# Kernel tuning notes

Hardware: AMD Instinct MI355X
Metric: run time of the kernel (lower is better)

The kernel has to match this reference:

```python
"""Hybrid bidirectional encoder block (1 layer) run on two request batches with shared weights.

Inputs:  x_prompt (BATCH, SEQ, D_MODEL), x_sample (DEC_BATCH, DEC_SEQ, D_MODEL),
         mem_prompt (BATCH, N_MEM, D_MODEL), mem_sample (DEC_BATCH, N_MEM, D_MODEL), weights.
Outputs: (y_prompt (BATCH, SEQ, D_MODEL), y_sample (DEC_BATCH, DEC_SEQ, D_MODEL)).

Layer: x + W_out( sum_b sigmoid(g_b(h)) * P_b( mixer_b(h) * silu(gate_b(h)) ) ), h = RMSNorm(x),
branches: A = LongNet dilated sliding-window attention with ALiBi, B = 2-D neighbourhood attention
with learned relative-position bias, M = cross-attention into memory tokens. Final RMSNorm.
"""
import jax, jax.numpy as jnp
from jax import lax
import numpy as np

D_MODEL = 1024
BATCH = 32
SEQ = 2048
DEPTH = 1
DEC_BATCH = 16
DEC_SEQ = 2048

N_MEM = 256
GRID_W = 64
HEAD_DIM = 64
A_GROUPS = ((128, 1), (512, 4), (2048, 16))
A_N_GROUPS = 3
A_HEADS = 8
A_WIDTH = A_HEADS * HEAD_DIM
B_HEADS = 8
B_WIDTH = B_HEADS * HEAD_DIM
NA_ROWS = 8
NA_COLS = 16
NA_Q_COLS = 16
NA_K_COLS = 32
M_HEADS = 4
M_HEAD_DIM = 128
M_WIDTH = M_HEADS * M_HEAD_DIM
N_BRANCH = 3
SPLITS = (A_N_GROUPS * A_WIDTH, A_N_GROUPS * A_WIDTH, A_N_GROUPS * A_WIDTH, A_WIDTH,
          B_WIDTH, B_WIDTH, B_WIDTH, B_WIDTH, M_WIDTH, M_WIDTH, N_BRANCH * D_MODEL)
D_IN = sum(SPLITS)
RMS_EPS = 1e-6
NEG_INF = -1e30


def _rmsnorm(x, g):
    x32 = x.astype(jnp.float32)
    y = x32 * lax.rsqrt(jnp.mean(x32 * x32, axis=-1, keepdims=True) + RMS_EPS)
    return (y * g.astype(jnp.float32)).astype(x.dtype)


def _dilated_group(q, k, v, window, dilation, slopes):
    '''One head group of dilated attention. q,k,v: (B,S,H,dh) f32, slopes (H,).
    Keys at offsets j*dilation, |j| <= window/(2*dilation), gathered by stride.
    Returns row max m (B,S,H), denominator l (B,S,H), unnormalised output o (B,S,H,dh).'''
    b, s, h, dh = q.shape
    reach = window // (2 * dilation)
    L = s // dilation
    nb = -(-L // reach)
    Lp = nb * reach

    def sub(t):
        return t.reshape(b, L, dilation, h, dh).transpose(0, 2, 1, 3, 4)

    qb = jnp.pad(sub(q), ((0, 0), (0, 0), (0, Lp - L), (0, 0), (0, 0))).reshape(b, dilation, nb, reach, h, dh)

    def kv_blocks(t):
        tp = jnp.pad(sub(t), ((0, 0), (0, 0), (reach, Lp - L + reach), (0, 0), (0, 0)))
        tp = tp.reshape(b, dilation, nb + 2, reach, h, dh)
        return jnp.concatenate([tp[:, :, 0:nb], tp[:, :, 1:nb + 1], tp[:, :, 2:nb + 2]], axis=3)

    kb, vb = kv_blocks(k), kv_blocks(v)
    scores = jnp.einsum('bdnqhe,bdnkhe->bhdnqk', qb, kb) * (dh ** -0.5)
    qi = np.arange(reach)[:, None]
    ki = np.arange(3 * reach)[None, :]
    off = ki - reach - qi
    kpos = np.arange(nb)[:, None, None] * reach + ki[None] - reach
    valid = (np.abs(off) <= reach)[None] & (kpos >= 0) & (kpos < L)
    dist = (np.abs(off) * dilation).astype(np.float32)
    alibi = -slopes[:, None, None] * dist
    sc = jnp.where(valid[None, None, None], scores + alibi[None, :, None, None], NEG_INF)
    m = jnp.max(sc, axis=-1, keepdims=True)
    p = jnp.exp(sc - m)
    l = jnp.sum(p, axis=-1)
    o = jnp.einsum('bhdnqk,bdnkhe->bhdnqe', p, vb)

    def unsub(t):
        rest = t.shape[5:]
        t = t.reshape(b, h, dilation, Lp, *rest)[:, :, :, :L]
        t = t.transpose((0, 3, 2, 1) + tuple(range(4, t.ndim)))
        return t.reshape(b, s, h, *rest)

    return unsub(m[..., 0]), unsub(l), unsub(o)


def _dilated_mixer(q, k, v):
    '''q,k,v: (B,S,G,H,dh). Group outputs combined per head slot, weighted by softmax denominators.'''
    n_heads = A_N_GROUPS * A_HEADS
    slopes = jnp.exp2(-8.0 * jnp.arange(1, n_heads + 1, dtype=jnp.float32) / n_heads).reshape(A_N_GROUPS, A_HEADS)
    ms, ls, os_ = [], [], []
    for g, (window, dilation) in enumerate(A_GROUPS):
        m, l, o = _dilated_group(q[:, :, g], k[:, :, g], v[:, :, g], window, dilation, slopes[g])
        ms.append(m); ls.append(l); os_.append(o)
    mm = jnp.stack(ms)
    w = jnp.exp(mm - jnp.max(mm, axis=0, keepdims=True))
    num = jnp.sum(w[..., None] * jnp.stack(os_), axis=0)
    den = jnp.sum(w * jnp.stack(ls), axis=0)
    return num / den[..., None]


def _neighbourhood_attention(q, k, v, rpb):
    '''q,k,v: (B,S,H,dh) f32 on a (ROWS, GRID_W) grid; rpb (H, 2*NA_ROWS-1, 2*NA_COLS-1).
    Each token attends to the clamped min(NA_ROWS,ROWS) x NA_COLS neighbourhood.'''
    b, s, h, dh = q.shape
    rows = s // GRID_W
    wr = min(NA_ROWS, rows)
    n_cb = GRID_W // NA_Q_COLS
    qc = np.arange(GRID_W).reshape(n_cb, NA_Q_COLS)
    sc = np.clip(qc - NA_COLS // 2, 0, GRID_W - NA_COLS)
    kstart = np.minimum(sc[:, 0], GRID_W - NA_K_COLS)
    kc = kstart[:, None] + np.arange(NA_K_COLS)[None]
    dc = kc[:, None, :] - qc[:, :, None]
    col_valid = (kc[:, None, :] >= sc[:, :, None]) & (kc[:, None, :] < sc[:, :, None] + NA_COLS)
    dc_idx = np.clip(dc + NA_COLS - 1, 0, 2 * NA_COLS - 2)
    col_bias = rpb[:, :, dc_idx]
    kg = k.reshape(b, rows, GRID_W, h, dh)
    vg = v.reshape(b, rows, GRID_W, h, dh)
    qrows = q.reshape(b, rows, n_cb, NA_Q_COLS, h, dh).transpose(1, 0, 2, 3, 4, 5)
    scale = dh ** -0.5

    def row_fn(args):
        r, q_r = args
        r0 = jnp.clip(r - wr // 2, 0, rows - wr)
        k_r = lax.dynamic_slice_in_dim(kg, r0, wr, axis=1)[:, :, kc]
        v_r = lax.dynamic_slice_in_dim(vg, r0, wr, axis=1)[:, :, kc]
        scores = jnp.einsum('bcqhe,bwcmhe->bhcqwm', q_r, k_r) * scale
        dr_idx = r0 + jnp.arange(wr) - r + NA_ROWS - 1
        bias = jnp.take(col_bias, dr_idx, axis=1).transpose(0, 2, 3, 1, 4)
        sc_ = jnp.where(col_valid[None, None, :, :, None, :], scores + bias[None], NEG_INF)
        p = jax.nn.softmax(sc_.reshape(b, h, n_cb, NA_Q_COLS, wr * NA_K_COLS), axis=-1)
        p = p.reshape(b, h, n_cb, NA_Q_COLS, wr, NA_K_COLS)
        return jnp.einsum('bhcqwm,bwcmhe->bcqhe', p, v_r)

    out = lax.map(row_fn, (jnp.arange(rows), qrows))
    return out.transpose(1, 0, 2, 3, 4, 5).reshape(b, s, h, dh)


def _memory_attention(q, mk, mv):
    '''q (B,S,Hm,dm), mk/mv (B,N_MEM,Hm,dm) f32; no positional bias (memory is an unordered set).'''
    scores = jnp.einsum('bshe,bnhe->bhsn', q, mk) * (q.shape[-1] ** -0.5)
    p = jax.nn.softmax(scores, axis=-1)
    return jnp.einsum('bhsn,bnhe->bshe', p, mv)


def _layer(x, mem, g_norm, g_mem, w_in, w_mem_kv, rpb, w_pa, w_pb, w_pm, w_out):
    b, s, _ = x.shape
    f32 = jnp.float32
    h = _rmsnorm(x, g_norm)
    proj = h @ w_in
    split_points = np.cumsum(SPLITS)[:-1].tolist()
    aq, ak, av, ag, bq, bk, bv, bg, mq, mg, merge = jnp.split(proj, split_points, axis=-1)

    def heads(t, *hd):
        return t.reshape(b, t.shape[1], *hd).astype(f32)

    a_out = _dilated_mixer(heads(aq, A_N_GROUPS, A_HEADS, HEAD_DIM),
                           heads(ak, A_N_GROUPS, A_HEADS, HEAD_DIM),
                           heads(av, A_N_GROUPS, A_HEADS, HEAD_DIM))
    b_out = _neighbourhood_attention(heads(bq, B_HEADS, HEAD_DIM), heads(bk, B_HEADS, HEAD_DIM),
                                     heads(bv, B_HEADS, HEAD_DIM), rpb.astype(f32))
    mem_h = _rmsnorm(mem, g_mem)
    mk, mv = jnp.split(mem_h @ w_mem_kv, 2, axis=-1)
    m_out = _memory_attention(heads(mq, M_HEADS, M_HEAD_DIM), heads(mk, M_HEADS, M_HEAD_DIM),
                              heads(mv, M_HEADS, M_HEAD_DIM))

    branch_a = (a_out.reshape(b, s, A_WIDTH).astype(x.dtype) * jax.nn.silu(ag)) @ w_pa
    branch_b = (b_out.reshape(b, s, B_WIDTH).astype(x.dtype) * jax.nn.silu(bg)) @ w_pb
    branch_m = (m_out.reshape(b, s, M_WIDTH).astype(x.dtype) * jax.nn.silu(mg)) @ w_pm
    gates = jax.nn.sigmoid(merge).reshape(b, s, N_BRANCH, D_MODEL)
    merged = gates[:, :, 0] * branch_a + gates[:, :, 1] * branch_b + gates[:, :, 2] * branch_m
    return x + merged @ w_out


def setup_inputs(seed: int = 0) -> dict:
    key = jax.random.key(seed)
    ks = jax.random.split(key, 16)
    nrm = jax.random.normal
    f32 = jnp.float32
    return {
        'x_prompt': nrm(ks[0], (BATCH, SEQ, D_MODEL), f32),
        'x_sample': nrm(ks[1], (DEC_BATCH, DEC_SEQ, D_MODEL), f32),
        'mem_prompt': nrm(ks[2], (BATCH, N_MEM, D_MODEL), f32),
        'mem_sample': nrm(ks[3], (DEC_BATCH, N_MEM, D_MODEL), f32),
        'norm_gain': 1.0 + 0.1 * nrm(ks[4], (DEPTH, D_MODEL), f32),
        'mem_norm_gain': 1.0 + 0.1 * nrm(ks[5], (DEPTH, D_MODEL), f32),
        'w_in': nrm(ks[6], (DEPTH, D_MODEL, D_IN), f32) * D_MODEL ** -0.5,
        'w_mem_kv': nrm(ks[7], (DEPTH, D_MODEL, 2 * M_WIDTH), f32) * D_MODEL ** -0.5,
        'rpb': 0.5 * nrm(ks[8], (DEPTH, B_HEADS, 2 * NA_ROWS - 1, 2 * NA_COLS - 1), f32),
        'w_proj_a': nrm(ks[9], (DEPTH, A_WIDTH, D_MODEL), f32) * A_WIDTH ** -0.5,
        'w_proj_b': nrm(ks[10], (DEPTH, B_WIDTH, D_MODEL), f32) * B_WIDTH ** -0.5,
        'w_proj_m': nrm(ks[11], (DEPTH, M_WIDTH, D_MODEL), f32) * M_WIDTH ** -0.5,
        'w_out': nrm(ks[12], (DEPTH, D_MODEL, D_MODEL), f32) * D_MODEL ** -0.5,
        'final_norm_gain': 1.0 + 0.1 * nrm(ks[13], (D_MODEL,), f32),
    }


def reference(x_prompt, x_sample, mem_prompt, mem_sample, norm_gain, mem_norm_gain, w_in, w_mem_kv,
              rpb, w_proj_a, w_proj_b, w_proj_m, w_out, final_norm_gain):
    def trunk(x, mem):
        for i in range(DEPTH):
            x = _layer(x, mem, norm_gain[i], mem_norm_gain[i], w_in[i], w_mem_kv[i], rpb[i],
                       w_proj_a[i], w_proj_b[i], w_proj_m[i], w_out[i])
        return _rmsnorm(x, final_norm_gain)

    y_prompt = trunk(x_prompt, mem_prompt)
    y_sample = trunk(x_sample, mem_sample)
    return (y_prompt, y_sample)
```

## Files before the change

### kernel.hip

```cpp
#include <hip/hip_runtime.h>
#include <hip/hip_cooperative_groups.h>
#include <cstdio>
#include <cstdint>
namespace cg = cooperative_groups;

#define LAS __attribute__((address_space(3)))
#define DI __device__ __forceinline__
typedef unsigned short bf16_t;
typedef short bf16x8 __attribute__((ext_vector_type(8)));
typedef short s16x4 __attribute__((ext_vector_type(4)));
typedef short v4i16_t __attribute__((ext_vector_type(4)));
typedef float f32x4 __attribute__((ext_vector_type(4)));
typedef float f32x16 __attribute__((ext_vector_type(16)));
typedef unsigned u32x4 __attribute__((ext_vector_type(4)));
typedef unsigned u32x2 __attribute__((ext_vector_type(2)));
typedef float f32x2_t __attribute__((ext_vector_type(2)));
typedef __bf16 bf16x2_t __attribute__((ext_vector_type(2)));

constexpr int DM = 1024, SEQ = 2048, NSEQ = 48, NTOK = NSEQ * SEQ, NPROMPT_TOK = 32 * SEQ, NMEM = 256, DIN = 11264;
constexpr int C_AQ = 0, C_AK = 1536, C_AV = 3072, C_AG = 4608, C_BQ = 5120, C_BK = 5632, C_BV = 6144, C_BG = 6656, C_MQ = 7168, C_MG = 7680, C_MERGE = 8192;
constexpr float LOG2E = 1.4426950408889634f;
constexpr float RMS_EPS = 1e-6f;

constexpr size_t OFF_WIN = 0;
constexpr size_t OFF_WKV = OFF_WIN + (size_t)DIN * DM * 2;
constexpr size_t OFF_WP = OFF_WKV + 2097152;
constexpr size_t OFF_WOUT = OFF_WP + 3145728;
constexpr size_t OFF_MEMH = OFF_WOUT + 2097152;
constexpr size_t OFF_MEMKV = OFF_MEMH + (size_t)NSEQ * NMEM * DM * 2;
constexpr size_t OFF_SSQ = OFF_MEMKV + (size_t)NSEQ * NMEM * DM * 2;
constexpr size_t OFF_CTR = OFF_SSQ + (size_t)NTOK * 16 * 4;
constexpr size_t OFF_PCNT = OFF_CTR + 16384;
constexpr size_t OFF_DYN = OFF_PCNT + 384 * 64;
DI constexpr size_t proj_bytes(int ch) { return (size_t)ch * SEQ * DIN * 2; }
DI constexpr size_t merged_bytes(int ch) { return (size_t)ch * SEQ * DM * 2; }
DI constexpr size_t lse_bytes(int ch) { return (size_t)ch * SEQ * 24 * 4; }
DI constexpr size_t hn_bytes(int ch) { return (size_t)ch * SEQ * DM * 2; }
static size_t ws_needed(int ch) { return OFF_DYN + (size_t)ch * SEQ * DM * 2 + (size_t)ch * SEQ * DIN * 2 + (size_t)ch * SEQ * DM * 2 + (size_t)ch * SEQ * 24 * 4; }

#ifndef PROBE
#define PROBE 0
#endif
#ifndef P1_WGM
#define P1_WGM 4
#endif
constexpr int LDS_PHASE = 155648, LDS_BYTES = LDS_PHASE + 64;

struct Args { const float* in[14]; float* out; unsigned char* ws; int ch, nchunk, step_lo, step_hi, coop, pad; };

DI unsigned pk2(float lo, float hi) { f32x2_t v = {lo, hi}; bf16x2_t b = __builtin_convertvector(v, bf16x2_t); return __builtin_bit_cast(unsigned, b); }
DI float bf_lo(unsigned w) { return __uint_as_float(w << 16); }
DI float bf_hi(unsigned w) { return __uint_as_float(w & 0xffff0000u); }
DI float fexp2(float x) { return __builtin_amdgcn_exp2f(x); }
DI float frcp(float x) { return __builtin_amdgcn_rcpf(x); }
DI float sigmoidf_(float x) { return frcp(1.0f + fexp2(-x * LOG2E)); }
DI float siluf_(float x) { return x * sigmoidf_(x); }
DI float wave_sum(float v) {
#pragma unroll
    for (int o = 1; o < 64; o <<= 1) v += __shfl_xor(v, o);
    return v;
}
DI int crow(int r, int hi) { return (r & 3) + 8 * (r >> 2) + 4 * hi; }

namespace pg8 {
constexpr int BM = 256, BK = 64, HALF = 128, HTB = HALF * BK * 2, STAGE_BYTES = 8 * HTB, NXCD = 8, WGM = 8;
DI int lds_byte(int r, int c) { const int st = (r >> 4) * 2 + (c >> 5), rr = r & 15, cc = c & 31, ob = rr * 64 + cc * 2; return st * 1024 + (ob ^ (((ob >> 9) & 1) << 5)); }
DI void stage_rc(int b, int& R, int& C) { const int st = b / 1024, sb = b % 1024, swz = sb ^ (((sb >> 9) & 1) << 5); R = (st >> 1) * 16 + swz / 64; C = (st & 1) * 32 + (swz % 64) / 2; }
DI int perm32(int rho) { const int n = rho >> 4, i = rho & 15; return 8 * (i >> 2) + 4 * n + (i & 3); }

struct Unit { int pm, pn, z; };
struct Gemm { const bf16_t* A; const bf16_t* Bt; int K, lda, ldb, a0, a1, a2; size_t zB; };

struct StaticOrder {
    int nM, nN, nwg, G, c, nz, wgm;
    DI void init(int M, int N, int nz_, int G_, int c_, int wgm_ = WGM) { nM = M / BM; nN = N / BM; nwg = nM * nN; G = G_; c = c_; nz = nz_; wgm = wgm_; }
    DI bool next(int i, Unit& u) const {
        const int it = i / nz; u.z = i - it * nz;
        const long L = (long)it * G + c; if (L >= nwg) return false;
        int wgid = (int)L; { const int q = nwg / NXCD, r = nwg % NXCD, xcd = wgid % NXCD, off = wgid / NXCD; wgid = (xcd < r ? xcd * (q + 1) : r * (q + 1) + (xcd - r) * q) + off; }
        const int nig = wgm * nN, gid = wgid / nig, fm = gid * wgm, gsz = (nM - fm) < wgm ? (nM - fm) : wgm;
        u.pm = fm + ((wgid % nig) % gsz); u.pn = (wgid % nig) / gsz; return true;
    }
};

struct EpiBf16 {
    static constexpr bool PERM = true;
    bf16_t* O; int ldc;
    DI void operator()(f32x4 (&acc)[2][2][4][2], const Unit& u, int wr, int wc, int fr, int fq) const {
        const int row0 = u.pm * BM + wr * 64 + fr; const int col0 = u.pn * BM + wc * 32 + 8 * fq;
#pragma unroll
        for (int ai = 0; ai < 2; ++ai)
#pragma unroll
            for (int m = 0; m < 4; ++m) { bf16_t* rowp = O + (size_t)(row0 + ai * HALF + m * 16) * ldc + col0;
#pragma unroll
                for (int bj = 0; bj < 2; ++bj) { const f32x4 v0 = acc[ai][bj][m][0], v1 = acc[ai][bj][m][1];
                    u32x4 w; w.x = pk2(v0[0], v0[1]); w.y = pk2(v0[2], v0[3]); w.z = pk2(v1[0], v1[1]); w.w = pk2(v1[2], v1[3]);
                    *(u32x4*)(rowp + bj * HALF) = w; } }
    }
};
struct EpiGate {
    static constexpr bool PERM = true;
    const bf16_t* proj; bf16_t* merged;
    DI void operator()(f32x4 (&acc)[2][2][4][2], const Unit& u, int wr, int wc, int fr, int fq) const {
        const int row0 = u.pm * BM + wr * 64 + fr; const int col0 = u.pn * BM + wc * 32 + 8 * fq;
        const bool rmw = (u.z != 0);
#pragma unroll
        for (int ai = 0; ai < 2; ++ai) {
            u32x4 gw[4][2], ov[4][2];
#pragma unroll
            for (int m = 0; m < 4; ++m)
#pragma unroll
                for (int bj = 0; bj < 2; ++bj) { const size_t row = (size_t)(row0 + ai * HALF + m * 16); const int col = col0 + bj * HALF;
                    gw[m][bj] = *(const u32x4*)(proj + row * DIN + C_MERGE + u.z * DM + col);
                    ov[m][bj] = rmw ? *(const u32x4*)(merged + row * DM + col) : (u32x4){0u, 0u, 0u, 0u}; }
            asm volatile("" ::: "memory");
#pragma unroll
            for (int m = 0; m < 4; ++m)
#pragma unroll
                for (int bj = 0; bj < 2; ++bj) { const size_t row = (size_t)(row0 + ai * HALF + m * 16); const int col = col0 + bj * HALF;
                    const f32x4 v0 = acc[ai][bj][m][0], v1 = acc[ai][bj][m][1]; const u32x4 g = gw[m][bj], o = ov[m][bj];
                    const float r0 = sigmoidf_(bf_lo(g.x)) * v0[0] + bf_lo(o.x), r1 = sigmoidf_(bf_hi(g.x)) * v0[1] + bf_hi(o.x), r2 = sigmoidf_(bf_lo(g.y)) * v0[2] + bf_lo(o.y), r3 = sigmoidf_(bf_hi(g.y)) * v0[3] + bf_hi(o.y);
                    const float r4 = sigmoidf_(bf_lo(g.z)) * v1[0] + bf_lo(o.z), r5 = sigmoidf_(bf_hi(g.z)) * v1[1] + bf_hi(o.z), r6 = sigmoidf_(bf_lo(g.w)) * v1[2] + bf_lo(o.w), r7 = sigmoidf_(bf_hi(g.w)) * v1[3] + bf_hi(o.w);
                    u32x4 w; w.x = pk2(r0, r1); w.y = pk2(r2, r3); w.z = pk2(r4, r5); w.w = pk2(r6, r7);
                    *(u32x4*)(merged + row * DM + col) = w; }
        }
    }
};
struct EpiOut {
    static constexpr bool PERM = true;
    const float* xp; const float* xs; float* out; float* xbuf; unsigned* cnt; const float* gain; int tok0; LAS unsigned char* lds_x;
    DI void operator()(f32x4 (&acc)[2][2][4][2], const Unit& u, int wr, int wc, int fr, int fq) const {
        const int row0 = u.pm * BM + wr * 64 + fr; const int col0 = u.pn * BM + wc * 32 + 8 * fq;
        const int tg0 = tok0 + row0;
        const float* xb = (tg0 < NPROMPT_TOK) ? xp + (size_t)tg0 * DM : xs + (size_t)(tg0 - NPROMPT_TOK) * DM;
        LAS float* part = (LAS float*)lds_x;
        LAS float* scl = (LAS float*)(lds_x + 4096);
        volatile LAS unsigned* flag = (volatile LAS unsigned*)(lds_x + 4096 + 1024);
#pragma unroll
        for (int ai = 0; ai < 2; ++ai) {
            f32x4 xv[4][2][2];
#pragma unroll
            for (int m = 0; m < 4; ++m)
#pragma unroll
                for (int bj = 0; bj < 2; ++bj) { const float* xr = xb + (size_t)(ai * HALF + m * 16) * DM + col0 + bj * HALF;
                    xv[m][bj][0] = *(const f32x4*)xr; xv[m][bj][1] = *(const f32x4*)(xr + 4); }
            asm volatile("" ::: "memory");
#pragma unroll
            for (int m = 0; m < 4; ++m) { float sq = 0.f;
#pragma unroll
                for (int bj = 0; bj < 2; ++bj) {
                    const f32x4 y0 = xv[m][bj][0] + acc[ai][bj][m][0], y1 = xv[m][bj][1] + acc[ai][bj][m][1];
                    sq += (y0[0] * y0[0] + y0[1] * y0[1]) + (y0[2] * y0[2] + y0[3] * y0[3]) + (y1[0] * y1[0] + y1[1] * y1[1]) + (y1[2] * y1[2] + y1[3] * y1[3]);
                    acc[ai][bj][m][0] = y0; acc[ai][bj][m][1] = y1; }
                sq += __shfl_xor(sq, 16); sq += __shfl_xor(sq, 32);
                if (fq == 0) part[(ai * HALF + wr * 64 + m * 16 + fr) * 4 + wc] = sq; }
        }
        __syncthreads();
        const int tid = threadIdx.x; const int panel = (tok0 >> 8) + u.pm;
        if (tid < 256) { const float t4 = (part[tid * 4] + part[tid * 4 + 1]) + (part[tid * 4 + 2] + part[tid * 4 + 3]);
            __hip_atomic_store(xbuf + ((size_t)(tok0 + u.pm * BM + tid)) * 4 + u.pn, t4, __ATOMIC_RELAXED, __HIP_MEMORY_SCOPE_AGENT); }
        asm volatile("s_waitcnt vmcnt(0)" ::: "memory");
        __syncthreads();
        if (tid < 64) {
            if (tid == 0) __hip_atomic_fetch_add(cnt + 16 * panel, 1u, __ATOMIC_RELAXED, __HIP_MEMORY_SCOPE_AGENT);
            unsigned sp = 0;
            while ((unsigned)__builtin_amdgcn_readfirstlane(__hip_atomic_load(cnt + 16 * panel, __ATOMIC_RELAXED, __HIP_MEMORY_SCOPE_AGENT)) < 4u) { __builtin_amdgcn_s_sleep(2); if (++sp > (1u << 22)) break; }
            if (tid == 0) flag[0] = 1u;
        }
        __syncthreads();
        if (tid < 256) { const float* xp4 = xbuf + ((size_t)(tok0 + u.pm * BM + tid)) * 4;
            const float a = __hip_atomic_load(xp4, __ATOMIC_RELAXED, __HIP_MEMORY_SCOPE_AGENT), b = __hip_atomic_load(xp4 + 1, __ATOMIC_RELAXED, __HIP_MEMORY_SCOPE_AGENT);
            const float c = __hip_atomic_load(xp4 + 2, __ATOMIC_RELAXED, __HIP_MEMORY_SCOPE_AGENT), d = __hip_atomic_load(xp4 + 3, __ATOMIC_RELAXED, __HIP_MEMORY_SCOPE_AGENT);
            scl[tid] = __builtin_amdgcn_rsqf(((a + b) + (c + d)) * (1.0f / DM) + RMS_EPS); }
        __syncthreads();
        f32x4 gv[2][2];
#pragma unroll
        for (int bj = 0; bj < 2; ++bj) { gv[bj][0] = *(const f32x4*)(gain + col0 + bj * HALF); gv[bj][1] = *(const f32x4*)(gain + col0 + bj * HALF + 4); }
#pragma unroll
        for (int ai = 0; ai < 2; ++ai)
#pragma unroll
            for (int m = 0; m < 4; ++m) { const int rl = ai * HALF + wr * 64 + m * 16 + fr; const float sc = scl[rl];
                float* orow = out + (size_t)(tok0 + u.pm * BM + rl) * DM;
#pragma unroll
                for (int bj = 0; bj < 2; ++bj) { const int col = col0 + bj * HALF;
                    *(f32x4*)(orow + col) = acc[ai][bj][m][0] * sc * gv[bj][0]; *(f32x4*)(orow + col + 4) = acc[ai][bj][m][1] * sc * gv[bj][1]; } }
        __syncthreads();
    }
};

template <class Epi, class Sched>
DI void gemm_phase(LAS unsigned char* lds, const Gemm g, const Sched& S, const Epi& E, const int tid) {
    const int wid = __builtin_amdgcn_readfirstlane(tid >> 6), lane = tid & 63, wr = wid >> 2, wc = wid & 3, fr = lane & 15, fq = lane >> 4;
    const int K = g.K, nt = K / BK;
    unsigned voffA[2], voffB[2];
#pragma unroll
    for (int i = 0; i < 2; ++i) { int R, C; stage_rc(tid * 16 + i * 8192, R, C); const int Rb = Epi::PERM ? ((R & ~31) + perm32(R & 31)) : R;
        voffA[i] = (unsigned)(R * g.lda + C) * 2u; voffB[i] = (unsigned)(Rb * g.ldb + C) * 2u; }
    const size_t kstep = (size_t)(BK * 2);
    const size_t hstepA = (size_t)HALF * g.lda * 2, hstepB = (size_t)HALF * g.ldb * 2;
    const size_t tstepA = 2 * hstepA, tstepB = 2 * hstepB;
    const unsigned ldsw = (unsigned)wid * 1024u;
    const int aoff = lds_byte(wr * 64 + fr, fq * 8), boff = lds_byte(wc * 32 + fr, fq * 8);
#define PG8_SA(b, h) (((b) * 2 + (h)) * HTB)
#define PG8_SB(b, h) ((4 + (b) * 2 + (h)) * HTB)
#define PG8_STAGE(bufoff, gbase, voff) do { _Pragma("unroll") for (int _i = 0; _i < 2; ++_i) \
        __builtin_amdgcn_global_load_lds((const unsigned*)((const char*)(gbase) + (voff)[_i]), (LAS unsigned*)(lds + (bufoff) + ldsw + _i * 8192), 16, 0, 0); } while (0)
#define PG8_LDA(dst, b, h) do { _Pragma("unroll") for (int m = 0; m < 4; ++m) _Pragma("unroll") for (int k = 0; k < 2; ++k) dst[m][k] = *(const LAS bf16x8*)(lds + PG8_SA(b, h) + aoff + m * 2048 + k * 1024); } while (0)
#define PG8_LDB(dst, b, h) do { _Pragma("unroll") for (int n = 0; n < 2; ++n) _Pragma("unroll") for (int k = 0; k < 2; ++k) dst[n][k] = *(const LAS bf16x8*)(lds + PG8_SB(b, h) + boff + n * 2048 + k * 1024); } while (0)
#define PG8_MMA(ai, bj, At, Bt) do { __builtin_amdgcn_s_setprio(1); _Pragma("unroll") for (int m = 0; m < 4; ++m) _Pragma("unroll") for (int n = 0; n < 2; ++n) _Pragma("unroll") for (int k = 0; k < 2; ++k) \
        acc[ai][bj][m][n] = __builtin_amdgcn_mfma_f32_16x16x32_bf16(Bt[n][k], At[m][k], acc[ai][bj][m][n], 0, 0, 0); __builtin_amdgcn_s_setprio(0); } while (0)
#define PG8_WAIT_V(n) asm volatile("s_waitcnt vmcnt(" #n ")" ::: "memory")
#define PG8_WAIT_L(n) asm volatile("s_waitcnt lgkmcnt(" #n ")" ::: "memory")
#define PG8_BAR __builtin_amdgcn_s_barrier()
#define PG8_SCHED __builtin_amdgcn_sched_barrier(0)
#define PG8_APTR(u) ((const char*)g.A + (size_t)((u).z == 0 ? g.a0 : ((u).z == 1 ? g.a1 : g.a2)) * 2 + (size_t)(u).pm * tstepA)
#define PG8_BPTR(u) ((const char*)g.Bt + (size_t)(u).z * g.zB * 2 + (size_t)(u).pn * tstepB)
    Unit cur, nxt; int ui = 0;
    if (!S.next(0, cur)) return;
    f32x4 acc[2][2][4][2];
#pragma unroll
    for (int a = 0; a < 2; ++a)
#pragma unroll
        for (int b = 0; b < 2; ++b)
#pragma unroll
            for (int m = 0; m < 4; ++m)
#pragma unroll
                for (int n = 0; n < 2; ++n) acc[a][b][m][n] = (f32x4){0.f, 0.f, 0.f, 0.f};
    bf16x8 At[4][2], B0[2][2], B1[2][2];
    const char* cA = PG8_APTR(cur); const char* cB = PG8_BPTR(cur);
    PG8_STAGE(PG8_SB(0, 0), cB, voffB); PG8_STAGE(PG8_SB(0, 1), cB + hstepB, voffB); PG8_STAGE(PG8_SA(0, 0), cA, voffA); PG8_STAGE(PG8_SA(0, 1), cA + hstepA, voffA);
    if (wr == 1) PG8_BAR;
    PG8_WAIT_V(2); PG8_BAR;
    PG8_STAGE(PG8_SB(1, 0), cB + kstep, voffB); PG8_STAGE(PG8_SA(1, 0), cA + kstep, voffA); PG8_STAGE(PG8_SB(1, 1), cB + hstepB + kstep, voffB);
    PG8_WAIT_V(6); PG8_BAR;
    for (;;) {
        const bool has_next = S.next(ui + 1, nxt);
        const char* nA = has_next ? PG8_APTR(nxt) : cA; const char* nB = has_next ? PG8_BPTR(nxt) : cB;
        for (int t = 0; t < nt; t += 2) {
            const bool last = (t == nt - 2);
            const char* a1 = cA + (size_t)(t + 1) * kstep;
            const char* a2 = last ? nA : cA + (size_t)(t + 2) * kstep; const char* b2 = last ? nB : cB + (size_t)(t + 2) * kstep;
            const char* a3 = a2 + kstep; const char* b3 = b2 + kstep;
            PG8_LDB(B0, 0, 0); PG8_LDB(B1, 0, 1); PG8_SCHED; PG8_LDA(At, 0, 0); PG8_STAGE(PG8_SA(1, 1), a1 + hstepA, voffA);
            PG8_WAIT_V(8); PG8_WAIT_L(0); PG8_BAR; PG8_MMA(0, 0, At, B0); PG8_MMA(0, 1, At, B1); PG8_BAR; PG8_SCHED;
            PG8_LDA(At, 0, 1); PG8_STAGE(PG8_SB(0, 0), b2, voffB); PG8_STAGE(PG8_SB(0, 1), b2 + hstepB, voffB); PG8_STAGE(PG8_SA(0, 0), a2, voffA);
            PG8_WAIT_V(8); PG8_WAIT_L(0); PG8_BAR; PG8_MMA(1, 0, At, B0); PG8_MMA(1, 1, At, B1); PG8_BAR; PG8_SCHED;
            PG8_LDB(B0, 1, 0); PG8_LDB(B1, 1, 1); PG8_SCHED; PG8_LDA(At, 1, 0); PG8_STAGE(PG8_SA(0, 1), a2 + hstepA, voffA);
            PG8_WAIT_V(8); PG8_WAIT_L(0); PG8_BAR; PG8_MMA(0, 0, At, B0); PG8_MMA(0, 1, At, B1); PG8_BAR; PG8_SCHED;
            PG8_LDA(At, 1, 1); PG8_STAGE(PG8_SB(1, 0), b3, voffB); PG8_STAGE(PG8_SB(1, 1), b3 + hstepB, voffB); PG8_STAGE(PG8_SA(1, 0), a3, voffA);
            PG8_WAIT_V(8); PG8_WAIT_L(0); PG8_BAR; PG8_MMA(1, 0, At, B0); PG8_MMA(1, 1, At, B1); PG8_BAR; PG8_SCHED;
        }
        if (wr == 0) PG8_BAR;
        E(acc, cur, wr, wc, fr, fq);
        if (!has_next) break;
#pragma unroll
        for (int a = 0; a < 2; ++a)
#pragma unroll
            for (int b = 0; b < 2; ++b)
#pragma unroll
                for (int m = 0; m < 4; ++m)
#pragma unroll
                    for (int n = 0; n < 2; ++n) acc[a][b][m][n] = (f32x4){0.f, 0.f, 0.f, 0.f};
        cur = nxt; cA = nA; cB = nB; ++ui;
        if (wr == 1) PG8_BAR;
    }
    PG8_WAIT_V(0);
    PG8_BAR;
#undef PG8_SA
#undef PG8_SB
#undef PG8_STAGE
#undef PG8_LDA
#undef PG8_LDB
#undef PG8_MMA
#undef PG8_WAIT_V
#undef PG8_WAIT_L
#undef PG8_BAR
#undef PG8_SCHED
#undef PG8_APTR
#undef PG8_BPTR
}
}

#define MFMA32(a, b, c) __builtin_amdgcn_mfma_f32_32x32x16_bf16((a), (b), (c), 0, 0, 0)
DI s16x4 vtr(LAS unsigned char* p) { return __builtin_bit_cast(s16x4, __builtin_amdgcn_ds_read_tr16_b64_v4i16((LAS v4i16_t*)p)); }

template <int D, class MaskT>
DI void tile_compute(const LAS unsigned char* krd, LAS unsigned char* vrd, const bf16x8 (&qf)[D / 16], const MaskT& maskt, f32x16 (&o)[D / 32], float& m, float& l) {
    constexpr int NKS = D / 16, NDB = D / 32;
    typedef float f32x8_t __attribute__((ext_vector_type(8)));
    f32x16 s;
#pragma unroll
    for (int i = 0; i < 16; ++i) s[i] = 0.f;
#pragma unroll
    for (int ks = 0; ks < NKS; ++ks) { const bf16x8 kf = *(const LAS bf16x8*)(krd + ks * 32); s = MFMA32(kf, qf[ks], s); }
    maskt(s);
    float mx = fmaxf(fmaxf(s[0], s[1]), s[2]);
    mx = fmaxf(fmaxf(mx, s[3]), s[4]); mx = fmaxf(fmaxf(mx, s[5]), s[6]); mx = fmaxf(fmaxf(mx, s[7]), s[8]); mx = fmaxf(fmaxf(mx, s[9]), s[10]);
    mx = fmaxf(fmaxf(mx, s[11]), s[12]); mx = fmaxf(fmaxf(mx, s[13]), s[14]); mx = fmaxf(mx, s[15]);
    mx = fmaxf(mx, __shfl_xor(mx, 32));
    const float mn = fmaxf(m, mx);
    if (__builtin_amdgcn_ballot_w64(mn > m) != 0ull) {
        const float alpha = fexp2(m - mn); l *= alpha;
#pragma unroll
        for (int d = 0; d < NDB; ++d) o[d] = o[d] * alpha;
    }
    m = mn;
    s = s - mn;
#pragma unroll
    for (int i = 0; i < 16; ++i) s[i] = fexp2(s[i]);
    { const f32x8_t a8 = s.lo + s.hi; const f32x4 a4 = a8.lo + a8.hi; l += (a4[0] + a4[1]) + (a4[2] + a4[3]); }
    u32x4 p0, p1;
    p0.x = pk2(s[0], s[1]); p0.y = pk2(s[2], s[3]); p0.z = pk2(s[4], s[5]); p0.w = pk2(s[6], s[7]);
    p1.x = pk2(s[8], s[9]); p1.y = pk2(s[10], s[11]); p1.z = pk2(s[12], s[13]); p1.w = pk2(s[14], s[15]);
    const bf16x8 pb0 = __builtin_bit_cast(bf16x8, p0), pb1 = __builtin_bit_cast(bf16x8, p1);
#pragma unroll
    for (int d = 0; d < NDB; ++d) {
        const s16x4 a0 = vtr(vrd + d * 2048), a1 = vtr(vrd + d * 2048 + 8 * 64);
        const s16x4 b0 = vtr(vrd + d * 2048 + 16 * 64), b1 = vtr(vrd + d * 2048 + 24 * 64);
        const bf16x8 va0 = __builtin_shufflevector(a0, a1, 0, 1, 2, 3, 4, 5, 6, 7), va1 = __builtin_shufflevector(b0, b1, 0, 1, 2, 3, 4, 5, 6, 7);
        o[d] = MFMA32(va0, pb0, o[d]);
        o[d] = MFMA32(va1, pb1, o[d]);
    }
}

template <int D, class MaskA, class MaskB>
DI void tile_compute2(const LAS unsigned char* krdA, LAS unsigned char* vrdA, const LAS unsigned char* krdB, LAS unsigned char* vrdB, const bf16x8 (&qf)[D / 16],
                      const MaskA& maskA, const MaskB& maskB, f32x16 (&o)[D / 32], float& m, float& l) {
    constexpr int NKS = D / 16, NDB = D / 32;
    typedef float f32x8_t __attribute__((ext_vector_type(8)));
    f32x16 sa, sb;
#pragma unroll
    for (int i = 0; i < 16; ++i) { sa[i] = 0.f; sb[i] = 0.f; }
#pragma unroll
    for (int ks = 0; ks < NKS; ++ks) { const bf16x8 ka = *(const LAS bf16x8*)(krdA + ks * 32), kb = *(const LAS bf16x8*)(krdB + ks * 32);
        sa = MFMA32(ka, qf[ks], sa); sb = MFMA32(kb, qf[ks], sb); }
    maskA(sa); maskB(sb);
    float mx = fmaxf(fmaxf(sa[0], sa[1]), sa[2]);
#pragma unroll
    for (int i = 3; i < 15; i += 2) mx = fmaxf(fmaxf(mx, sa[i]), sa[i + 1]);
    mx = fmaxf(fmaxf(mx, sa[15]), sb[0]);
#pragma unroll
    for (int i = 1; i < 15; i += 2) mx = fmaxf(fmaxf(mx, sb[i]), sb[i + 1]);
    mx = fmaxf(mx, sb[15]);
    mx = fmaxf(mx, __shfl_xor(mx, 32));
    const float mn = fmaxf(m, mx);
    if (__builtin_amdgcn_ballot_w64(mn > m) != 0ull) {
        const float alpha = fexp2(m - mn); l *= alpha;
#pragma unroll
        for (int d = 0; d < NDB; ++d) o[d] = o[d] * alpha;
    }
    m = mn;
    sa = sa - mn; sb = sb - mn;
#pragma unroll
    for (int i = 0; i < 16; ++i) { sa[i] = fexp2(sa[i]); sb[i] = fexp2(sb[i]); }
    { const f32x16 t = sa + sb; const f32x8_t a8 = t.lo + t.hi; const f32x4 a4 = a8.lo + a8.hi; l += (a4[0] + a4[1]) + (a4[2] + a4[3]); }
    u32x4 p0, p1, p2, p3;
    p0.x = pk2(sa[0], sa[1]); p0.y = pk2(sa[2], sa[3]); p0.z = pk2(sa[4], sa[5]); p0.w = pk2(sa[6], sa[7]);
    p1.x = pk2(sa[8], sa[9]); p1.y = pk2(sa[10], sa[11]); p1.z = pk2(sa[12], sa[13]); p1.w = pk2(sa[14], sa[15]);
    p2.x = pk2(sb[0], sb[1]); p2.y = pk2(sb[2], sb[3]); p2.z = pk2(sb[4], sb[5]); p2.w = pk2(sb[6], sb[7]);
    p3.x = pk2(sb[8], sb[9]); p3.y = pk2(sb[10], sb[11]); p3.z = pk2(sb[12], sb[13]); p3.w = pk2(sb[14], sb[15]);
    const bf16x8 pa0 = __builtin_bit_cast(bf16x8, p0), pa1 = __builtin_bit_cast(bf16x8, p1), pb0 = __builtin_bit_cast(bf16x8, p2), pb1 = __builtin_bit_cast(bf16x8, p3);
#pragma unroll
    for (int d = 0; d < NDB; ++d) {
        const s16x4 a0 = vtr(vrdA + d * 2048), a1 = vtr(vrdA + d * 2048 + 8 * 64), a2 = vtr(vrdA + d * 2048 + 16 * 64), a3 = vtr(vrdA + d * 2048 + 24 * 64);
        const s16x4 b0 = vtr(vrdB + d * 2048), b1 = vtr(vrdB + d * 2048 + 8 * 64), b2 = vtr(vrdB + d * 2048 + 16 * 64), b3 = vtr(vrdB + d * 2048 + 24 * 64);
        o[d] = MFMA32(__builtin_shufflevector(a0, a1, 0, 1, 2, 3, 4, 5, 6, 7), pa0, o[d]);
        o[d] = MFMA32(__builtin_shufflevector(a2, a3, 0, 1, 2, 3, 4, 5, 6, 7), pa1, o[d]);
        o[d] = MFMA32(__builtin_shufflevector(b0, b1, 0, 1, 2, 3, 4, 5, 6, 7), pb0, o[d]);
        o[d] = MFMA32(__builtin_shufflevector(b2, b3, 0, 1, 2, 3, 4, 5, 6, 7), pb1, o[d]);
    }
}

template <int D, class KTok, class MaskF>
DI void attn_run(const bf16_t* qp, const bf16_t* kbase, const bf16_t* vbase, size_t pitch, int ntiles, const KTok& ktok, const MaskF& maskf,
                 LAS unsigned char* vimg, f32x16 (&o)[D / 32], float& m_out, float& l_out, const int lane) {
    const int r = lane & 31, hi = lane >> 5;
    constexpr int NKS = D / 16, NDB = D / 32, CPR = D / 8, RPI = 64 / CPR, NI = 32 / RPI, KSTR = D * 2 + 16;
    LAS unsigned char* kimg = vimg + D * 64;
    bf16x8 qf[NKS];
#pragma unroll
    for (int ks = 0; ks < NKS; ++ks) qf[ks] = *(const bf16x8*)(qp + 16 * ks + 8 * hi);
#pragma unroll
    for (int d = 0; d < NDB; ++d)
#pragma unroll
        for (int i = 0; i < 16; ++i) o[d][i] = 0.f;
    float m = -1e30f, l = 0.f;
    const int vkey = lane / CPR, vc = lane % CPR;
    LAS unsigned char* vwr = vimg + (vc >> 2) * 2048 + vkey * 64 + (vc & 3) * 16;
    LAS unsigned char* kwr = kimg + vkey * KSTR + vc * 16;
    const LAS unsigned char* krd = kimg + r * KSTR + hi * 16;
    const int dgrp = (lane >> 4) & 1, tq = (lane & 15) >> 2, tp = lane & 3;
    LAS unsigned char* vrd = vimg + (4 * hi + tq) * 64 + (16 * dgrp + 4 * tp) * 2;
    u32x4 kk[3][NI], vv[3][NI];
#define AR_LOAD(J, T) do { const int _t = ((T) < ntiles) ? (T) : (ntiles - 1); _Pragma("unroll") for (int i = 0; i < NI; ++i) { \
        const size_t ro = (size_t)ktok(_t, i * RPI + vkey) * pitch + 8 * vc; kk[J][i] = *(const u32x4*)(kbase + ro); vv[J][i] = *(const u32x4*)(vbase + ro); } } while (0)
#define AR_STEP(J, T) do { _Pragma("unroll") for (int i = 0; i < NI; ++i) { *(LAS u32x4*)(kwr + i * RPI * KSTR) = kk[J][i]; *(LAS u32x4*)(vwr + i * RPI * 64) = vv[J][i]; } \
        asm volatile("" ::: "memory"); AR_LOAD(J, (T) + 3); \
        { const int _tt = (T); tile_compute<D>(krd, vrd, qf, [&](f32x16& s) { maskf(_tt, s); }, o, m, l); } asm volatile("" ::: "memory"); } while (0)
    AR_LOAD(0, 0); AR_LOAD(1, 1); AR_LOAD(2, 2);
    for (int t = 0; t < ntiles; t += 3) {
        AR_STEP(0, t);
        if (t + 1 < ntiles) AR_STEP(1, t + 1);
        if (t + 2 < ntiles) AR_STEP(2, t + 2);
    }
#undef AR_LOAD
#undef AR_STEP
    m_out = m; l_out = l + __shfl_xor(l, 32);
}

struct Ctx {
    const float* in[14]; float* out; unsigned char* ws;
    bf16_t *win_t, *wkv_t, *wp_t, *wout_t, *hn, *memh, *memkv, *proj, *merged; float *ssq, *lse;
    int ch, G, tid, bid;
};

DI void unit_M(const Ctx& X, int chunk, int u, LAS unsigned char* vimg, int dry) {
    const int lane = X.tid & 63, r = lane & 31, hi = lane >> 5;
    const int seq = u >> 8, rem = u & 255, h = rem >> 6, tile = rem & 63;
    const int tok = seq * SEQ + tile * 32 + r;
    bf16_t* prow = X.proj + (size_t)tok * DIN;
    const int gseq = chunk * X.ch + seq;
    const bf16_t* kb = X.memkv + (size_t)gseq * NMEM * DM + h * 128;
    f32x16 o[4]; float m, l;
    const float c1 = 0.08838834764831845f * LOG2E;
    attn_run<128>(prow + C_MQ + h * 128, kb, kb + 512, (size_t)DM, 8,
                  [](int t, int kk) { return t * 32 + kk; },
                  [c1](int, f32x16& s) {
#pragma unroll
                      for (int i = 0; i < 16; ++i) s[i] *= c1; },
                  vimg, o, m, l, lane);
    const float inv = frcp(l);
#pragma unroll
    for (int d = 0; d < 4; ++d)
#pragma unroll
        for (int gq = 0; gq < 4; ++gq) {
            const int d0 = 32 * d + 8 * gq + 4 * hi;
            const u32x2 gt = *(const u32x2*)(prow + C_MG + h * 128 + d0);
            u32x2 w; w.x = pk2(o[d][4 * gq] * inv * siluf_(bf_lo(gt.x)), o[d][4 * gq + 1] * inv * siluf_(bf_hi(gt.x)));
            w.y = pk2(o[d][4 * gq + 2] * inv * siluf_(bf_lo(gt.y)), o[d][4 * gq + 3] * inv * siluf_(bf_hi(gt.y)));
            *(u32x2*)(dry ? X.merged + (size_t)tok * DM + h * 128 + d0 : prow + C_MQ + h * 128 + d0) = w;
        }
}

DI void unit_B(const Ctx& X, int u, LAS unsigned char* vimg, const LAS float* rpb_lds, int dry) {
    const int lane = X.tid & 63, r = lane & 31, hi = lane >> 5;
    const int seq = u >> 9, rem = u & 511, h = rem >> 6, pt = rem & 63, rp = pt >> 2, cb = pt & 3;
    const int qr = 2 * rp + (r >> 4), qc = 16 * cb + (r & 15);
    const int tok = seq * SEQ + qr * 64 + qc;
    bf16_t* prow = X.proj + (size_t)tok * DIN;
    const int ra = 2 * rp - 4, rb = 2 * rp + 1 - 4;
    const int krlo = ra < 0 ? 0 : (ra > 24 ? 24 : ra), krhi = (rb < 0 ? 0 : (rb > 24 ? 24 : rb)) + 7;
    const int sc0 = 16 * cb - 8; const int kstart0 = sc0 < 0 ? 0 : (sc0 > 48 ? 48 : sc0); const int kstart = kstart0 > 32 ? 32 : kstart0;
    const int r0q = (qr - 4) < 0 ? 0 : ((qr - 4) > 24 ? 24 : (qr - 4));
    const int scq = (qc - 8) < 0 ? 0 : ((qc - 8) > 48 ? 48 : (qc - 8));
    const int lo = scq - kstart;
    const float fl = (float)(4 * hi - lo) - 7.5f;
    const int dcb = kstart - qc + 15 + 16 + 4 * hi;
    const LAS float* rp_h = rpb_lds + h * (15 * 64);
    const bf16_t* kb = X.proj + (size_t)seq * SEQ * DIN + C_BK + h * 64;
    const float c1 = 0.125f * LOG2E;
    f32x16 o[2]; float m, l;
#if PROBE == 8
    const size_t bpitch = dry ? (size_t)64 : (size_t)DIN;
#else
    const size_t bpitch = DIN;
#endif
#if PROBE == 9
    const int bnt = dry ? 1 : (krhi - krlo + 1);
#else
    const int bnt = krhi - krlo + 1;
#endif
    attn_run<64>(prow + C_BQ + h * 64, kb, kb + (C_BV - C_BK), bpitch, bnt,
                 [krlo, kstart](int t, int kk) { return (krlo + t) * 64 + kstart + kk; },
                 [=](int t, f32x16& s) {
                     const int kr = krlo + t; const bool rowok = (kr >= r0q) && (kr <= r0q + 7);
                     int dr = kr - qr + 7; dr = dr < 0 ? 0 : (dr > 14 ? 14 : dr);
                     const volatile LAS float* bp = rp_h + dr * 64 + dcb;
                     const float flt = rowok ? fl : 1e9f;
#define BEL(i, CF) { const float b = bp[CF]; const float tt = (float)(CF) + flt; s[i] = (fabsf(tt) <= 7.5f) ? fmaf(s[i], c1, b) : -1e30f; }
                     BEL(0, 0) BEL(1, 1) BEL(2, 2) BEL(3, 3) BEL(4, 8) BEL(5, 9) BEL(6, 10) BEL(7, 11) BEL(8, 16) BEL(9, 17) BEL(10, 18) BEL(11, 19) BEL(12, 24) BEL(13, 25) BEL(14, 26) BEL(15, 27)
#undef BEL
                 },
                 vimg, o, m, l, lane);
    const float inv = frcp(l);
#pragma unroll
    for (int d = 0; d < 2; ++d)
#pragma unroll
        for (int gq = 0; gq < 4; ++gq) {
            const int d0 = 32 * d + 8 * gq + 4 * hi;
            const u32x2 gt = *(const u32x2*)(prow + C_BG + h * 64 + d0);
            u32x2 w; w.x = pk2(o[d][4 * gq] * inv * siluf_(bf_lo(gt.x)), o[d][4 * gq + 1] * inv * siluf_(bf_hi(gt.x)));
            w.y = pk2(o[d][4 * gq + 2] * inv * siluf_(bf_lo(gt.y)), o[d][4 * gq + 3] * inv * siluf_(bf_hi(gt.y)));
            *(u32x2*)(dry ? X.merged + (size_t)tok * DM + 512 + h * 64 + d0 : prow + C_BQ + h * 64 + d0) = w;
        }
}

DI void unit_A(const Ctx& X, int u, LAS unsigned char* vimg, int dry) {
    const int lane = X.tid & 63, r = lane & 31, hi = lane >> 5;
    const int seq = u / 1536, rem = u - seq * 1536, g = rem >> 9, rem2 = rem & 511, h = rem2 >> 6, tt = rem2 & 63;
    const int sh = 2 * g, tpr = 64 >> sh, res = tt / tpr, tl = tt - res * tpr;
    const int tok = seq * SEQ + (((32 * tl + r) << sh) + res);
    bf16_t* prow = X.proj + (size_t)tok * DIN;
    const int jt0 = (tl - 2) < 0 ? 0 : (tl - 2), jt1 = (tl + 2) > (tpr - 1) ? (tpr - 1) : (tl + 2);
    const float slope = fexp2(-(float)(g * 8 + h + 1) * (1.0f / 3.0f));
    const float c1 = 0.125f * LOG2E, c2 = slope * (float)(1 << sh) * LOG2E;
    const bf16_t* kb = X.proj + ((size_t)seq * SEQ + res) * DIN + C_AK + g * 512 + h * 64;
    f32x16 o[2]; float m, l;
    attn_run<64>(prow + C_AQ + g * 512 + h * 64, kb, kb + (C_AV - C_AK), (size_t)DIN, jt1 - jt0 + 1,
                 [jt0, sh](int t, int kk) { return (32 * (jt0 + t) + kk) << sh; },
                 [=](int t, f32x16& s) {
                     const int base = 32 * (jt0 + t - tl) - r;
#pragma unroll
                     for (int i = 0; i < 16; ++i) { const int off = base + crow(i, hi); const int ao = off < 0 ? -off : off;
                         s[i] = (ao <= 64) ? (s[i] * c1 - c2 * (float)ao) : -1e30f; } },
                 vimg, o, m, l, lane);
    const float inv = frcp(l);
#pragma unroll
    for (int d = 0; d < 2; ++d)
#pragma unroll
        for (int gq = 0; gq < 4; ++gq) {
            const int d0 = 32 * d + 8 * gq + 4 * hi;
            u32x2 w; w.x = pk2(o[d][4 * gq] * inv, o[d][4 * gq + 1] * inv); w.y = pk2(o[d][4 * gq + 2] * inv, o[d][4 * gq + 3] * inv);
            *(u32x2*)(dry ? X.merged + (size_t)tok * DM + ((g * 512 + h * 64 + d0) & 1023) : prow + C_AQ + g * 512 + h * 64 + d0) = w;
        }
    if (hi == 0) X.lse[(size_t)tok * 24 + g * 8 + h] = m + __builtin_amdgcn_logf(l);
}

DI void rms_rows(const float* __restrict__ src, const float* __restrict__ gain, bf16_t* dst, int nrows, int gw, int nw, int tid) {
    const int lane = tid & 63;
    f32x4 gv[4];
#pragma unroll
    for (int i = 0; i < 4; ++i) gv[i] = *(const f32x4*)(gain + i * 256 + lane * 4);
    for (int row = gw; row < nrows; row += nw) {
        const float* p = src + (size_t)row * DM; f32x4 v[4]; float ss = 0.f;
#pragma unroll
        for (int i = 0; i < 4; ++i) { v[i] = *(const f32x4*)(p + i * 256 + lane * 4); ss += (v[i][0] * v[i][0] + v[i][1] * v[i][1]) + (v[i][2] * v[i][2] + v[i][3] * v[i][3]); }
        ss = wave_sum(ss);
        const float sc = __builtin_amdgcn_rsqf(ss * (1.0f / DM) + RMS_EPS);
#pragma unroll
        for (int i = 0; i < 4; ++i) { u32x2 w; w.x = pk2(v[i][0] * sc * gv[i][0], v[i][1] * sc * gv[i][1]); w.y = pk2(v[i][2] * sc * gv[i][2], v[i][3] * sc * gv[i][3]);
            *(u32x2*)(dst + (size_t)row * DM + i * 256 + lane * 4) = w; }
    }
}

DI void rms_tokens(const float* __restrict__ xp, const float* __restrict__ xs, const float* __restrict__ gain, bf16_t* dst, int tok0, int nrows, int gw, int nw, int tid, int split = NPROMPT_TOK) {
    const int lane = tid & 63;
    f32x4 gv[4];
#pragma unroll
    for (int i = 0; i < 4; ++i) gv[i] = *(const f32x4*)(gain + i * 256 + lane * 4);
    for (int row0 = gw; row0 < nrows; row0 += 4 * nw) {
        f32x4 v[4][4];
#pragma unroll
        for (int u = 0; u < 4; ++u) { const int row = (row0 + u * nw < nrows) ? row0 + u * nw : row0; const int tg = tok0 + row;
            const float* p = (tg < split) ? xp + (size_t)tg * DM : xs + (size_t)(tg - split) * DM;
#pragma unroll
            for (int i = 0; i < 4; ++i) v[u][i] = *(const f32x4*)(p + i * 256 + lane * 4); }
#pragma unroll
        for (int u = 0; u < 4; ++u) { const int row = row0 + u * nw; float ss = 0.f;
#pragma unroll
            for (int i = 0; i < 4; ++i) ss += (v[u][i][0] * v[u][i][0] + v[u][i][1] * v[u][i][1]) + (v[u][i][2] * v[u][i][2] + v[u][i][3] * v[u][i][3]);
            ss = wave_sum(ss);
            const float sc = __builtin_amdgcn_rsqf(ss * (1.0f / DM) + RMS_EPS);
            if (row < nrows) {
#pragma unroll
                for (int i = 0; i < 4; ++i) { u32x2 w; w.x = pk2(v[u][i][0] * sc * gv[i][0], v[u][i][1] * sc * gv[i][1]); w.y = pk2(v[u][i][2] * sc * gv[i][2], v[u][i][3] * sc * gv[i][3]);
                    *(u32x2*)(dst + (size_t)row * DM + i * 256 + lane * 4) = w; } } }
    }
}

DI void transpose_tiles(const float* __restrict__ W, int K, int N, bf16_t* WT, LAS float* tile, int bid, int nb, int tid) {
    const int tn = N / 64, ntile = (K / 64) * tn;
    for (int t = bid; t < ntile; t += nb) {
        const int k0 = (t / tn) * 64, n0 = (t % tn) * 64;
#pragma unroll
        for (int i = 0; i < 2; ++i) { const int kk = (tid >> 4) + 32 * i, n4 = (tid & 15) * 4;
            const f32x4 v = *(const f32x4*)(W + (size_t)(k0 + kk) * N + n0 + n4);
            tile[kk * 65 + n4] = v[0]; tile[kk * 65 + n4 + 1] = v[1]; tile[kk * 65 + n4 + 2] = v[2]; tile[kk * 65 + n4 + 3] = v[3]; }
        __syncthreads();
        { const int n = tid >> 3, kc = (tid & 7) * 8;
          u32x4 w; w.x = pk2(tile[(kc + 0) * 65 + n], tile[(kc + 1) * 65 + n]); w.y = pk2(tile[(kc + 2) * 65 + n], tile[(kc + 3) * 65 + n]);
          w.z = pk2(tile[(kc + 4) * 65 + n], tile[(kc + 5) * 65 + n]); w.w = pk2(tile[(kc + 6) * 65 + n], tile[(kc + 7) * 65 + n]);
          *(u32x4*)(WT + (size_t)(n0 + n) * K + k0 + kc) = w; }
        __syncthreads();
    }
}

DI void phase_p0(const Ctx& X, LAS unsigned char* lds) {
    const int tid = X.tid; const int wave = __builtin_amdgcn_readfirstlane(tid >> 6);
    const int gw = X.bid * 8 + wave, nw = X.G * 8, bid = X.bid, nb = X.G;
    LAS float* tile = (LAS float*)lds;
    transpose_tiles(X.in[6], DM, DIN, X.win_t, tile, bid, nb, tid);
    transpose_tiles(X.in[7], DM, DM, X.wkv_t, tile, (bid + 64) % nb, nb, tid);
    transpose_tiles(X.in[9], 512, DM, X.wp_t, tile, (bid + 128) % nb, nb, tid);
    transpose_tiles(X.in[10], 512, DM, X.wp_t + 1024 * 512, tile, (bid + 160) % nb, nb, tid);
    transpose_tiles(X.in[11], 512, DM, X.wp_t + 2 * 1024 * 512, tile, (bid + 192) % nb, nb, tid);
    transpose_tiles(X.in[12], DM, DM, X.wout_t, tile, (bid + 224) % nb, nb, tid);
    rms_tokens(X.in[0], X.in[1], X.in[4], X.hn, 0, X.ch * SEQ, gw, nw, tid);
    rms_tokens(X.in[2], X.in[3], X.in[5], X.memh, 0, NSEQ * NMEM, gw, nw, tid, 32 * NMEM);
}

constexpr int A_SLOT = 8704;
struct AUnit { int seq, g, h, blk; };
DI AUnit a_decode(int ub) { AUnit a; a.seq = ub / 192; const int rem = ub - a.seq * 192; a.g = rem >> 6; a.h = (rem & 63) >> 3; a.blk = rem & 7; return a; }
DI void a_issue(const Ctx& X, const AUnit& a, int wave, int lkv, int lkey, int lc, int r, int hi, u32x4 (&L)[12], bf16x8 (&qn)[4]) {
    const int sh = 2 * a.g, T = 64 >> sh;
    const bf16_t* base = X.proj + (size_t)a.seq * SEQ * DIN + (lkv ? C_AV : C_AK) + a.g * 512 + a.h * 64 + 8 * lc;
    const int res01 = (a.g == 0) ? 0 : (a.blk >> 1), qt0 = (a.g == 0) ? 8 * a.blk : 8 * (a.blk & 1);
#pragma unroll
    for (int j = 0; j < 12; ++j) {
        int res_j, kt_j; bool valid;
        if (a.g < 2) { res_j = res01; kt_j = qt0 - 2 + j; valid = (kt_j >= 0) && (kt_j < T); }
        else { res_j = 2 * a.blk + (j >> 2); kt_j = j & 3; valid = (j < 8); }
        if (valid) L[j] = *(const u32x4*)(base + (size_t)(((32 * kt_j + lkey) << sh) + res_j) * DIN);
        else L[j] = (u32x4){0u, 0u, 0u, 0u};
    }
    const int res_w = (a.g < 2) ? res01 : 2 * a.blk + (wave >> 2), qt_w = (a.g < 2) ? qt0 + wave : (wave & 3);
    const bf16_t* qp = X.proj + ((size_t)a.seq * SEQ + (((32 * qt_w + r) << sh) + res_w)) * DIN + C_AQ + a.g * 512 + a.h * 64;
#pragma unroll
    for (int ks = 0; ks < 4; ++ks) qn[ks] = *(const bf16x8*)(qp + 16 * ks + 8 * hi);
}
DI void a_block_phase(const Ctx& X, LAS unsigned char* lds) {
    const int tid = X.tid, lane = tid & 63, wave = __builtin_amdgcn_readfirstlane(tid >> 6), r = lane & 31, hi = lane >> 5;
    LAS unsigned char* slots = lds + 16384;
    const int nunits = X.ch * 192;
    const int lkv = tid >> 8, lkey = (tid >> 3) & 31, lc = tid & 7;
    const int lwoff = lkv ? ((lc >> 2) * 2048 + lkey * 64 + (lc & 3) * 16) : (4096 + lkey * 144 + lc * 16);
    const int dgrp = (lane >> 4) & 1, tq = (lane & 15) >> 2, tp = lane & 3;
    const int vrd_off = (4 * hi + tq) * 64 + (16 * dgrp + 4 * tp) * 2, krd_off = 4096 + r * 144 + hi * 16;
    u32x4 L[12]; bf16x8 qn[4];
    int ub = X.bid;
    if (ub < nunits) { const AUnit a = a_decode(ub); a_issue(X, a, wave, lkv, lkey, lc, r, hi, L, qn); }
    while (ub < nunits) {
        const AUnit a = a_decode(ub);
        __syncthreads();
#pragma unroll
        for (int j = 0; j < 12; ++j) *(LAS u32x4*)(slots + j * A_SLOT + lwoff) = L[j];
        bf16x8 qf[4];
#pragma unroll
        for (int ks = 0; ks < 4; ++ks) qf[ks] = qn[ks];
        __syncthreads();
        const int ubn = ub + X.G;
        if (ubn < nunits) { const AUnit an = a_decode(ubn); a_issue(X, an, wave, lkv, lkey, lc, r, hi, L, qn); }
        const int sh = 2 * a.g, T = 64 >> sh;
        const int res01 = (a.g == 0) ? 0 : (a.blk >> 1), qt0 = (a.g == 0) ? 8 * a.blk : 8 * (a.blk & 1);
        const int res_w = (a.g < 2) ? res01 : 2 * a.blk + (wave >> 2), qt_w = (a.g < 2) ? qt0 + wave : (wave & 3);
        const int ktbase = (a.g < 2) ? qt0 - 2 : -4 * (wave >> 2);
        const int kt0 = (qt_w - 2) < 0 ? 0 : (qt_w - 2), kt1 = (qt_w + 2) > (T - 1) ? (T - 1) : (qt_w + 2);
        const float slope = fexp2(-(float)(a.g * 8 + a.h + 1) * (1.0f / 3.0f));
        const float c1 = 0.125f * LOG2E, c2 = slope * (float)(1 << sh) * LOG2E;
        f32x16 o[2]; float m = -1e30f, l = 0.f;
#pragma unroll
        for (int d = 0; d < 2; ++d)
#pragma unroll
            for (int i = 0; i < 16; ++i) o[d][i] = 0.f;
        const float dl = (float)(4 * hi - r);
        const f32x16 cfv = {0.f, 1.f, 2.f, 3.f, 8.f, 9.f, 10.f, 11.f, 16.f, 17.f, 18.f, 19.f, 24.f, 25.f, 26.f, 27.f};
        for (int kt = kt0; kt <= kt1; ++kt) {
            LAS unsigned char* sl = slots + (kt - ktbase) * A_SLOT;
            const int dlt = kt - qt_w;
            if (dlt == 0) {
                tile_compute<64>(sl + krd_off, sl + vrd_off, qf, [=](f32x16& s) {
                    const f32x16 dv = cfv + dl;
#pragma unroll
                    for (int i = 0; i < 16; ++i) s[i] = fmaf(s[i], c1, -c2 * fabsf(dv[i])); }, o, m, l);
            } else {
                const float B = (dlt > 0) ? -c2 : c2, A = -c2 * 32.f * (float)(dlt > 0 ? dlt : -dlt) + B * dl;
                const bool edge = (dlt == 2) || (dlt == -2);
                const float thr = edge ? -c2 * 64.5f : -3e38f;
                tile_compute<64>(sl + krd_off, sl + vrd_off, qf, [=](f32x16& s) {
                    const f32x16 bias = cfv * B + A;
                    s = s * c1 + bias;
                    if (edge) {
#pragma unroll
                        for (int i = 0; i < 16; ++i) s[i] = (bias[i] >= thr) ? s[i] : -1e30f; } }, o, m, l);
            }
        }
        l += __shfl_xor(l, 32);
        const float inv = frcp(l);
        const int tok = a.seq * SEQ + (((32 * qt_w + r) << sh) + res_w);
        bf16_t* prow = X.proj + (size_t)tok * DIN + C_AQ + a.g * 512 + a.h * 64;
#pragma unroll
        for (int d = 0; d < 2; ++d)
#pragma unroll
            for (int gq = 0; gq < 4; ++gq) {
                const int d0 = 32 * d + 8 * gq + 4 * hi;
                u32x2 w; w.x = pk2(o[d][4 * gq] * inv, o[d][4 * gq + 1] * inv); w.y = pk2(o[d][4 * gq + 2] * inv, o[d][4 * gq + 3] * inv);
                *(u32x2*)(prow + d0) = w;
            }
        if (hi == 0) X.lse[(size_t)tok * 24 + a.g * 8 + a.h] = m + __builtin_amdgcn_logf(l);
        ub = ubn;
    }
    __syncthreads();
}

constexpr int M_SLOT = 16896;
DI void m_block_phase(const Ctx& X, int chunk, LAS unsigned char* lds) {
    const int tid = X.tid, lane = tid & 63, wave = __builtin_amdgcn_readfirstlane(tid >> 6), r = lane & 31, hi = lane >> 5;
    LAS unsigned char* slots = lds + 16384;
    const int nunits = X.ch * 16;
    const int lkey = tid >> 4, lc = tid & 15;
    const int kwoff = 8192 + lkey * 272 + lc * 16, vwoff = (lc >> 2) * 2048 + lkey * 64 + (lc & 3) * 16;
    const int dgrp = (lane >> 4) & 1, tq = (lane & 15) >> 2, tp = lane & 3;
    const int vrd_off = (4 * hi + tq) * 64 + (16 * dgrp + 4 * tp) * 2, krd_off = 8192 + r * 272 + hi * 16;
    const float c1 = 0.08838834764831845f * LOG2E;
    for (int um = X.bid; um < nunits; um += X.G) {
        const int seq = um >> 4, h = (um >> 2) & 3, pair = um & 3;
        const int gseq = chunk * X.ch + seq;
        const bf16_t* kb = X.memkv + (size_t)gseq * NMEM * DM + h * 128 + 8 * lc;
        __syncthreads();
        {
            u32x4 LK[8], LV[8];
#pragma unroll
            for (int j = 0; j < 8; ++j) { const bf16_t* p = kb + (size_t)(32 * j + lkey) * DM; LK[j] = *(const u32x4*)p; LV[j] = *(const u32x4*)(p + 512); }
#pragma unroll
            for (int j = 0; j < 8; ++j) { *(LAS u32x4*)(slots + j * M_SLOT + kwoff) = LK[j]; *(LAS u32x4*)(slots + j * M_SLOT + vwoff) = LV[j]; }
        }
        __syncthreads();
        for (int rep = 0; rep < 2; ++rep) {
            const int tok = seq * SEQ + ((2 * pair + rep) * 8 + wave) * 32 + r;
            bf16_t* prow = X.proj + (size_t)tok * DIN;
            bf16x8 qf[8];
#pragma unroll
            for (int ks = 0; ks < 8; ++ks) qf[ks] = *(const bf16x8*)(prow + C_MQ + h * 128 + 16 * ks + 8 * hi);
            f32x16 o[4]; float m = -1e30f, l = 0.f;
#pragma unroll
            for (int d = 0; d < 4; ++d)
#pragma unroll
                for (int i = 0; i < 16; ++i) o[d][i] = 0.f;
            for (int t = 0; t < 8; t += 2) {
                LAS unsigned char* sa_ = slots + t * M_SLOT; LAS unsigned char* sb_ = sa_ + M_SLOT;
                tile_compute2<128>(sa_ + krd_off, sa_ + vrd_off, sb_ + krd_off, sb_ + vrd_off, qf, [c1](f32x16& s) { s = s * c1; }, [c1](f32x16& s) { s = s * c1; }, o, m, l);
            }
            l += __shfl_xor(l, 32);
            const float inv = frcp(l);
#pragma unroll
            for (int d = 0; d < 4; ++d)
#pragma unroll
                for (int gq = 0; gq < 4; ++gq) {
                    const int d0 = 32 * d + 8 * gq + 4 * hi;
                    const u32x2 gt = *(const u32x2*)(prow + C_MG + h * 128 + d0);
                    u32x2 w; w.x = pk2(o[d][4 * gq] * inv * siluf_(bf_lo(gt.x)), o[d][4 * gq + 1] * inv * siluf_(bf_hi(gt.x)));
                    w.y = pk2(o[d][4 * gq + 2] * inv * siluf_(bf_lo(gt.y)), o[d][4 * gq + 3] * inv * siluf_(bf_hi(gt.y)));
                    *(u32x2*)(prow + C_MQ + h * 128 + d0) = w;
                }
        }
    }
    __syncthreads();
}

struct BUnit { int seq, h, rp, cb, krlo, nt, kstart; };
DI BUnit b_decode(int u) {
    BUnit b; b.seq = u >> 9; const int rem = u & 511; b.h = rem >> 6; const int pt = rem & 63; b.rp = pt >> 2; b.cb = pt & 3;
    const int ra = 2 * b.rp - 4, rb = 2 * b.rp - 3;
    b.krlo = ra < 0 ? 0 : (ra > 24 ? 24 : ra); const int krhi = (rb < 0 ? 0 : (rb > 24 ? 24 : rb)) + 7; b.nt = krhi - b.krlo + 1;
    const int sc0 = 16 * b.cb - 8; const int k0 = sc0 < 0 ? 0 : (sc0 > 48 ? 48 : sc0); b.kstart = k0 > 32 ? 32 : k0;
    return b;
}
DI void b_stream_phase(const Ctx& X, LAS unsigned char* vimg, const LAS float* rpb_lds, int gw, int nw, int nB) {
    const int lane = X.tid & 63, r = lane & 31, hi = lane >> 5;
    constexpr int KSTR = 144;
    LAS unsigned char* kimg = vimg + 4096;
    const int vkey = lane >> 3, vc = lane & 7;
    LAS unsigned char* vwr = vimg + (vc >> 2) * 2048 + vkey * 64 + (vc & 3) * 16;
    LAS unsigned char* kwr = kimg + vkey * KSTR + vc * 16;
    const LAS unsigned char* krd = kimg + r * KSTR + hi * 16;
    const int dgrp = (lane >> 4) & 1, tq = (lane & 15) >> 2, tp = lane & 3;
    LAS unsigned char* vrd = vimg + (4 * hi + tq) * 64 + (16 * dgrp + 4 * tp) * 2;
    const float c1 = 0.125f * LOG2E;
    int u = gw; if (u >= nB) return;
    BUnit cu = b_decode(u);
    int pu = u, ptile = 0; BUnit pb = cu;
    u32x4 kk[2][4], vv[2][4];
#define B_PF(J) do { if (pu < nB) { const bf16_t* _kb = X.proj + ((size_t)pb.seq * SEQ + (pb.krlo + ptile) * 64 + pb.kstart + vkey) * DIN + C_BK + pb.h * 64 + 8 * vc; \
        _Pragma("unroll") for (int i = 0; i < 4; ++i) { kk[J][i] = *(const u32x4*)(_kb + (size_t)(8 * i) * DIN); vv[J][i] = *(const u32x4*)(_kb + (size_t)(8 * i) * DIN + (C_BV - C_BK)); } \
        if (++ptile == pb.nt) { pu += nw; ptile = 0; if (pu < nB) pb = b_decode(pu); } } } while (0)
    B_PF(0); B_PF(1);
    bf16x8 qf[4], qn[4]; u32x2 gg[8];
    int qr, qc, dcb; float fl;
#define B_LANE(b) do { qr = 2 * (b).rp + (r >> 4); qc = 16 * (b).cb + (r & 15); \
        const int _scq = (qc - 8) < 0 ? 0 : ((qc - 8) > 48 ? 48 : (qc - 8)); fl = (float)(4 * hi - (_scq - (b).kstart)) - 7.5f; dcb = (b).kstart - qc + 31 + 4 * hi; } while (0)
#define B_PROW(b) (X.proj + ((size_t)(b).seq * SEQ + qr * 64 + qc) * DIN)
#define B_Q(b, Q) do { const int _qr = 2 * (b).rp + (r >> 4), _qc = 16 * (b).cb + (r & 15); const bf16_t* _p = X.proj + ((size_t)(b).seq * SEQ + _qr * 64 + _qc) * DIN; \
        _Pragma("unroll") for (int ks = 0; ks < 4; ++ks) Q[ks] = *(const bf16x8*)(_p + C_BQ + (b).h * 64 + 16 * ks + 8 * hi); } while (0)
#define B_G(b) do { _Pragma("unroll") for (int d = 0; d < 2; ++d) _Pragma("unroll") for (int gq = 0; gq < 4; ++gq) gg[d * 4 + gq] = *(const u32x2*)(B_PROW(b) + C_BG + (b).h * 64 + 32 * d + 8 * gq + 4 * hi); } while (0)
    B_LANE(cu); B_Q(cu, qf); B_G(cu);
    { const int nu = u + nw; if (nu < nB) { const BUnit nb = b_decode(nu); B_Q(nb, qn); } }
    f32x16 o[2]; float m = -1e30f, l = 0.f; int t = 0;
#pragma unroll
    for (int d = 0; d < 2; ++d)
#pragma unroll
        for (int i = 0; i < 16; ++i) o[d][i] = 0.f;
    bool done = false;
#define B_STEP(J) do { \
        _Pragma("unroll") for (int i = 0; i < 4; ++i) { *(LAS u32x4*)(kwr + i * 8 * KSTR) = kk[J][i]; *(LAS u32x4*)(vwr + i * 8 * 64) = vv[J][i]; } \
        asm volatile("" ::: "memory"); \
        B_PF(J); \
        { const int kr = cu.krlo + t; const int r0q = (qr - 4) < 0 ? 0 : ((qr - 4) > 24 ? 24 : (qr - 4)); const bool rowok = (kr >= r0q) && (kr <= r0q + 7); int dr = kr - qr + 7; dr = dr < 0 ? 0 : (dr > 14 ? 14 : dr); \
          const LAS float* bp = rpb_lds + cu.h * (15 * 64) + dr * 64 + dcb; const float flt = rowok ? fl : 1e9f; \
          f32x16 bb; BLD(0, 0) BLD(1, 1) BLD(2, 2) BLD(3, 3) BLD(4, 8) BLD(5, 9) BLD(6, 10) BLD(7, 11) BLD(8, 16) BLD(9, 17) BLD(10, 18) BLD(11, 19) BLD(12, 24) BLD(13, 25) BLD(14, 26) BLD(15, 27) \
          asm volatile("" : "+v"(bb)); \
          tile_compute<64>(krd, vrd, qf, [=](f32x16& s) { \
              BEL(0, 0) BEL(1, 1) BEL(2, 2) BEL(3, 3) BEL(4, 8) BEL(5, 9) BEL(6, 10) BEL(7, 11) BEL(8, 16) BEL(9, 17) BEL(10, 18) BEL(11, 19) BEL(12, 24) BEL(13, 25) BEL(14, 26) BEL(15, 27) }, o, m, l); } \
        asm volatile("" ::: "memory"); \
        if (++t == cu.nt) { \
            l += __shfl_xor(l, 32); const float inv = frcp(l); bf16_t* prow = B_PROW(cu); \
            _Pragma("unroll") for (int d = 0; d < 2; ++d) _Pragma("unroll") for (int gq = 0; gq < 4; ++gq) { const u32x2 gt = gg[d * 4 + gq]; u32x2 w; \
                w.x = pk2(o[d][4 * gq] * inv * siluf_(bf_lo(gt.x)), o[d][4 * gq + 1] * inv * siluf_(bf_hi(gt.x))); \
                w.y = pk2(o[d][4 * gq + 2] * inv * siluf_(bf_lo(gt.y)), o[d][4 * gq + 3] * inv * siluf_(bf_hi(gt.y))); \
                *(u32x2*)(prow + C_BQ + cu.h * 64 + 32 * d + 8 * gq + 4 * hi) = w; } \
            u += nw; \
            if (u >= nB) done = true; \
            else { cu = b_decode(u); B_LANE(cu); \
                _Pragma("unroll") for (int ks = 0; ks < 4; ++ks) qf[ks] = qn[ks]; \
                B_G(cu); \
                { const int nu = u + nw; if (nu < nB) { const BUnit nb = b_decode(nu); B_Q(nb, qn); } } \
                m = -1e30f; l = 0.f; t = 0; \
                _Pragma("unroll") for (int d = 0; d < 2; ++d) _Pragma("unroll") for (int i = 0; i < 16; ++i) o[d][i] = 0.f; } } } while (0)
#define BLD(i, CF) bb[i] = bp[CF];
#define BEL(i, CF) { const float tt = (float)(CF) + flt; s[i] = (fabsf(tt) <= 7.5f) ? fmaf(s[i], c1, bb[i]) : -1e30f; }
    for (;;) {
        B_STEP(0); if (done) break;
        B_STEP(1); if (done) break;
    }
#undef BEL
#undef BLD
#undef B_STEP
#undef B_Q
#undef B_G
#undef B_LANE
#undef B_PROW
#undef B_PF
}

DI void phase_attn(const Ctx& X0, int chunk, LAS unsigned char* lds, int dry) {
    Ctx X = X0; X.bid = (X0.G % 8 == 0) ? (X0.bid % 8) * (X0.G / 8) + X0.bid / 8 : X0.bid;
    const int tid = X.tid, wave = __builtin_amdgcn_readfirstlane(tid >> 6);
    LAS float* rp = (LAS float*)lds;
    for (int i = tid; i < 8 * 15 * 64; i += 512) { const int col = i & 63, hr = i >> 6;
        rp[i] = (col >= 16 && col <= 46) ? X.in[8][hr * 31 + (col - 16)] * LOG2E : 0.f; }
    __syncthreads();
    LAS unsigned char* vimg = lds + 32768 + wave * 8704;
    const int gw = X.bid * 8 + wave, nw = X.G * 8;
    const int nB = X.ch * 512;
    b_stream_phase(X, vimg, rp, gw, nw, nB);
    __syncthreads();
    { Ctx X2 = X; int t2 = X.tid; asm volatile("" : "+v"(t2)); X2.tid = t2; m_block_phase(X2, chunk, lds); }
    { Ctx X3 = X; int t3 = X.tid; asm volatile("" : "+v"(t3)); X3.tid = t3; a_block_phase(X3, lds); }
    __syncthreads();
}

DI void phase_combine(const Ctx& X, int chunk, int nchunk) {
    const int lane = X.tid & 63, wave = __builtin_amdgcn_readfirstlane(X.tid >> 6);
    const int gw = X.bid * 8 + wave, nw = X.G * 8, ntok = X.ch * SEQ;
    const int h = lane >> 3;
    for (int t0 = gw; t0 < ntok; t0 += 4 * nw) {
        u32x4 a[4], b[4], c[4], gt[4]; float l0[4], l1[4], l2[4];
#pragma unroll
        for (int u = 0; u < 4; ++u) { const int t = (t0 + u * nw < ntok) ? t0 + u * nw : t0; const bf16_t* prow = X.proj + (size_t)t * DIN;
            l0[u] = X.lse[(size_t)t * 24 + h]; l1[u] = X.lse[(size_t)t * 24 + 8 + h]; l2[u] = X.lse[(size_t)t * 24 + 16 + h];
            a[u] = *(const u32x4*)(prow + 8 * lane); b[u] = *(const u32x4*)(prow + 512 + 8 * lane); c[u] = *(const u32x4*)(prow + 1024 + 8 * lane);
            gt[u] = *(const u32x4*)(prow + C_AG + 8 * lane); }
#pragma unroll
        for (int u = 0; u < 4; ++u) { const int t = t0 + u * nw;
            const float mx = fmaxf(l0[u], fmaxf(l1[u], l2[u]));
            float w0 = fexp2(l0[u] - mx), w1 = fexp2(l1[u] - mx), w2 = fexp2(l2[u] - mx);
            const float inv = frcp(w0 + w1 + w2); w0 *= inv; w1 *= inv; w2 *= inv;
            u32x4 w;
#define CMB(f) pk2((w0 * bf_lo(a[u].f) + w1 * bf_lo(b[u].f) + w2 * bf_lo(c[u].f)) * siluf_(bf_lo(gt[u].f)), (w0 * bf_hi(a[u].f) + w1 * bf_hi(b[u].f) + w2 * bf_hi(c[u].f)) * siluf_(bf_hi(gt[u].f)))
            w.x = CMB(x); w.y = CMB(y); w.z = CMB(z); w.w = CMB(w);
#undef CMB
            if (t < ntok) *(u32x4*)(X.proj + (size_t)t * DIN + 8 * lane) = w; }
    }
    if (chunk + 1 < nchunk) rms_tokens(X.in[0], X.in[1], X.in[4], X.hn, (chunk + 1) * ntok, ntok, gw, nw, X.tid);
}

#define XB_TMO      128
#define XB_XCNT(j)  (256  + 64 * (j))
#define XB_XSUB(j)  (1280 + 64 * (j))
#define XB_XGEN(j)  (2304 + 64 * (j))
#define XB_TOP      3328
#define XB_TOPGEN   3392
#define XCD_BAR_WORDS 3456
#define XB_SPIN_CAP (1u << 20)
DI unsigned xb_ld(unsigned* p) { return __hip_atomic_load(p, __ATOMIC_RELAXED, __HIP_MEMORY_SCOPE_AGENT); }
DI unsigned xb_add(unsigned* p, unsigned v) { return __hip_atomic_fetch_add(p, v, __ATOMIC_RELAXED, __HIP_MEMORY_SCOPE_AGENT); }
DI unsigned xb_xcc_id() { return (unsigned)__builtin_amdgcn_s_getreg((3 << 11) | 20) & 0xFu; }
#define XB_SPIN(cond, bar) do { unsigned _sp = 0; while (cond) { __builtin_amdgcn_s_sleep(1); \
    if ((++_sp & 255u) == 0u) { if (xb_ld(&(bar)[XB_TMO])) break; if (_sp > XB_SPIN_CAP) { atomicAdd(&(bar)[XB_TMO], 1u); break; } } } } while (0)
DI void xcd_barrier_complete(unsigned* bar, unsigned x, unsigned& nloc, unsigned& nx) {
    const unsigned G = gridDim.x;
    unsigned sum, cnt, mine, sp = 0u;
    for (;;) {
        sum = 0u; cnt = 0u; mine = 0u;
#pragma unroll
        for (unsigned j = 0; j < 16; ++j) { const unsigned c = xb_ld(&bar[XB_XCNT(j)]); sum += c; cnt += (c > 0u) ? 1u : 0u; mine = (j == x) ? c : mine; }
        if (sum == G) break;
        __builtin_amdgcn_s_sleep(1);
        if ((++sp & 255u) == 0u) { if (xb_ld(&bar[XB_TMO])) break; if (sp > XB_SPIN_CAP) { atomicAdd(&bar[XB_TMO], 1u); break; } }
    }
    nloc = mine > 0u ? mine : 1u; nx = cnt > 0u ? cnt : 1u;
}
DI void xcd_barrier(unsigned* bar, volatile LAS unsigned* st) {
    asm volatile("s_waitcnt vmcnt(0)" ::: "memory");
    __syncthreads();
    if (threadIdx.x == 0) {
        __builtin_amdgcn_s_waitcnt(0);
        const unsigned x = xb_xcc_id();
        unsigned nloc = st[0], nx = st[1];
        if (nloc == 0u) { xcd_barrier_complete(bar, x, nloc, nx); st[0] = nloc; st[1] = nx; }
        const unsigned old = xb_add(&bar[XB_XSUB(x)], 1u);
        const unsigned gen = old / nloc;
        if (old + 1u == (gen + 1u) * nloc) {
            __builtin_amdgcn_fence(__ATOMIC_RELEASE, "agent");
            asm volatile("s_waitcnt vmcnt(0)" ::: "memory");
            const unsigned og = xb_add(&bar[XB_TOP], 1u);
            const unsigned tg = og / nx;
            if (og + 1u == (tg + 1u) * nx) xb_add(&bar[XB_TOPGEN], 1u);
            else XB_SPIN(xb_ld(&bar[XB_TOPGEN]) == tg, bar);
            __builtin_amdgcn_fence(__ATOMIC_ACQUIRE, "agent");
            xb_add(&bar[XB_XGEN(x)], 1u);
            asm volatile("s_waitcnt vmcnt(0)" ::: "memory");
        } else {
            XB_SPIN(xb_ld(&bar[XB_XGEN(x)]) == gen, bar);
            __builtin_amdgcn_fence(__ATOMIC_ACQUIRE, "agent");
            asm volatile("s_waitcnt vmcnt(0)" ::: "memory");
        }
    }
    __syncthreads();
}

__global__ void __launch_bounds__(512, 2) mega(Args a) {
    extern __shared__ __attribute__((aligned(16))) unsigned char lds_raw[];
    LAS unsigned char* lds = (LAS unsigned char*)lds_raw;
    typedef const Args __attribute__((address_space(4))) * KArgP;
    KArgP ap0 = (KArgP)__builtin_amdgcn_kernarg_segment_ptr();
    const int step_lo = ap0->step_lo, step_hi = ap0->step_hi;
    volatile LAS unsigned* bst = (volatile LAS unsigned*)(lds + LDS_PHASE);
    if (threadIdx.x == 0) { bst[0] = 0u; bst[1] = 0u; }
    __syncthreads();
    for (int step = step_lo; step < step_hi; ++step) {
        KArgP ap = ap0; asm volatile("" : "+s"(ap));
        int tid_ = threadIdx.x; asm volatile("" : "+v"(tid_));
        int bid_ = blockIdx.x; asm volatile("" : "+s"(bid_));
        Ctx X;
#pragma unroll
        for (int i = 0; i < 14; ++i) X.in[i] = ap->in[i];
        unsigned char* const ws = ap->ws; const int ch = ap->ch, nchunk = ap->nchunk, coop = ap->coop;
        X.out = ap->out; X.ws = ws; X.ch = ch; X.G = gridDim.x; X.tid = tid_; X.bid = bid_;
        X.win_t = (bf16_t*)(ws + OFF_WIN); X.wkv_t = (bf16_t*)(ws + OFF_WKV); X.wp_t = (bf16_t*)(ws + OFF_WP); X.wout_t = (bf16_t*)(ws + OFF_WOUT);
        X.hn = (bf16_t*)(ws + OFF_DYN); X.memh = (bf16_t*)(ws + OFF_MEMH); X.memkv = (bf16_t*)(ws + OFF_MEMKV); X.ssq = (float*)(ws + OFF_SSQ);
        X.proj = (bf16_t*)(ws + OFF_DYN + hn_bytes(ch)); X.merged = (bf16_t*)(ws + OFF_DYN + hn_bytes(ch) + proj_bytes(ch)); X.lse = (float*)(ws + OFF_DYN + hn_bytes(ch) + proj_bytes(ch) + merged_bytes(ch));
        const int Mc = ch * SEQ;
        bool sync_after = true;
        if (step == 0) {
            if (bid_ == 0) for (int i = tid_; i < XCD_BAR_WORDS + (int)((OFF_DYN - OFF_PCNT) / 4) + (16384 / 4 - XCD_BAR_WORDS); i += 512) __hip_atomic_store((unsigned*)(ws + OFF_CTR) + i, 0u, __ATOMIC_RELAXED, __HIP_MEMORY_SCOPE_AGENT);
            phase_p0(X, lds);
        } else {
            const int chunk = (step - 1) / 5, k = (step - 1) % 5;
            if (k == 0) {
                if (chunk == 0) {
                    pg8::Gemm g{X.memh, X.wkv_t, DM, DM, DM, 0, 0, 0, 0}; pg8::StaticOrder S; S.init(NSEQ * NMEM, DM, 1, X.G, X.bid);
                    pg8::EpiBf16 E{X.memkv, DM};
                    pg8::gemm_phase<pg8::EpiBf16, pg8::StaticOrder>(lds, g, S, E, X.tid);
                }
                pg8::Gemm g{X.hn, X.win_t, DM, DM, DM, 0, 0, 0, 0}; pg8::StaticOrder S; S.init(Mc, DIN, 1, X.G, X.bid, P1_WGM);
                pg8::EpiBf16 E{X.proj, DIN};
#if PROBE == 1
                for (int rep = 0; rep < 2; ++rep)
#endif
                pg8::gemm_phase<pg8::EpiBf16, pg8::StaticOrder>(lds, g, S, E, X.tid);
            } else if (k == 1) {
#if PROBE == 2
                for (int rep = 0; rep < 2; ++rep) { int dry = 1 - rep; asm volatile("" : "+s"(dry)); phase_attn(X, chunk, lds, dry); }
#else
                phase_attn(X, chunk, lds, 0);
#endif
            } else if (k == 2) {
                phase_combine(X, chunk, nchunk);
            } else if (k == 3) {
                pg8::Gemm g{X.proj, X.wp_t, 512, DIN, 512, C_AQ, C_BQ, C_MQ, (size_t)1024 * 512}; pg8::StaticOrder S; S.init(Mc, DM, 3, X.G, X.bid, 4);
                pg8::EpiGate E{X.proj, X.merged};
#if PROBE == 6
                { pg8::EpiBf16 E0{X.merged, DM}; pg8::gemm_phase<pg8::EpiBf16, pg8::StaticOrder>(lds, g, S, E0, X.tid); }
#endif
#if PROBE == 3
                for (int rep = 0; rep < 2; ++rep)
#endif
                pg8::gemm_phase<pg8::EpiGate, pg8::StaticOrder>(lds, g, S, E, X.tid);
            } else {
                pg8::Gemm g{X.merged, X.wout_t, DM, DM, DM, 0, 0, 0, 0}; pg8::StaticOrder S; S.init(Mc, DM, 1, X.G, X.bid, 4);
                pg8::EpiOut E{X.in[0], X.in[1], X.out, X.ssq, (unsigned*)(ws + OFF_PCNT), X.in[13], chunk * Mc, lds + 131072};
#if PROBE == 4
                for (int rep = 0; rep < 2; ++rep)
#endif
                pg8::gemm_phase<pg8::EpiOut, pg8::StaticOrder>(lds, g, S, E, X.tid);
                if (chunk + 1 < nchunk) sync_after = false;
            }
        }
        if (coop && sync_after && step + 1 < step_hi) {
            if (step == 0) { cg::this_grid().sync();
                if (threadIdx.x == 0) (void)xb_add((unsigned*)(ws + OFF_CTR) + XB_XCNT(xb_xcc_id()), 1u); }
            else xcd_barrier((unsigned*)(ws + OFF_CTR), bst);
        }
    }
}

extern "C" void kernel_launch(void* const* d_in, const int* in_sizes, int n_in, void* d_out, int out_size, void* d_ws, size_t ws_size, hipStream_t stream) {
    static int grid = 0, ch = 0, coop = 1;
    if (grid == 0) {
        int dev = 0, cus = 0, per_cu = 0;
        if (hipGetDevice(&dev) != hipSuccess || hipDeviceGetAttribute(&cus, hipDeviceAttributeMultiprocessorCount, dev) != hipSuccess) { fprintf(stderr, "kernel_launch: device query failed\n"); grid = -1; return; }
        if (hipFuncSetAttribute((const void*)mega, hipFuncAttributeMaxDynamicSharedMemorySize, LDS_BYTES) != hipSuccess) { fprintf(stderr, "kernel_launch: hipFuncSetAttribute failed\n"); grid = -1; return; }
        if (hipOccupancyMaxActiveBlocksPerMultiprocessor(&per_cu, (const void*)mega, 512, LDS_BYTES) != hipSuccess || per_cu < 1) { fprintf(stderr, "kernel_launch: occupancy query says %d\n", per_cu); per_cu = 1; }
        (void)hipGetLastError();
        grid = cus * 1;
        const int cands[8] = {16, 8, 6, 4, 3, 2, 1, 1};
        for (int i = 0; i < 8; ++i) if (ws_needed(cands[i]) <= ws_size) { ch = cands[i]; break; }
        if (ch == 0) { fprintf(stderr, "kernel_launch: workspace too small (%zu)\n", ws_size); grid = -1; return; }
        fprintf(stderr, "kernel_launch: grid %d, per_cu %d, ch %d, ws %zu\n", grid, per_cu, ch, ws_size);
    }
    if (grid < 0) return;
    Args a{};
    for (int i = 0; i < 14; ++i) a.in[i] = (const float*)d_in[i];
    a.out = (float*)d_out; a.ws = (unsigned char*)d_ws; a.ch = ch; a.nchunk = NSEQ / ch; a.pad = 0;
    const int nsteps = 1 + 5 * a.nchunk;
    if (coop) {
        a.step_lo = 0; a.step_hi = nsteps; a.coop = 1;
        void* args[] = {&a};
        hipError_t e = hipLaunchCooperativeKernel((const void*)mega, dim3(grid), dim3(512), args, LDS_BYTES, stream);
        if (e == hipSuccess) return;
        fprintf(stderr, "kernel_launch: cooperative launch failed: %s; falling back to one launch per phase\n", hipGetErrorString(e));
        (void)hipGetLastError();
        coop = 0;
    }
    for (int s = 0; s < nsteps; ++s) {
        a.step_lo = s; a.step_hi = s + 1; a.coop = 0;
        hipLaunchKernelGGL(mega, dim3(grid), dim3(512), LDS_BYTES, stream, a);
    }
}
```

Baseline: 4.011 ms.

## Pad projection buffer row pitch and simplify memory attention tile loop

Raises the row stride of the large projection workspace from DIN to DIN+64 elements, so rows no longer sit at a power-of-two-like pitch that can cause channel or cache-set conflicts in the strided attention gathers and GEMM epilogues. It also drops the two-tile tile_compute2 path in memory cross-attention and returns to one tile per step, and removes the explicit workgroup-grouping argument (4) from two GEMM schedulers so they use the default. The padding adds a little workspace memory and some unused bandwidth per row.

```diff
diff --git a/kernel.hip b/kernel.hip
--- a/kernel.hip
+++ b/kernel.hip
@@ -18,6 +18,7 @@
 typedef __bf16 bf16x2_t __attribute__((ext_vector_type(2)));
 
 constexpr int DM = 1024, SEQ = 2048, NSEQ = 48, NTOK = NSEQ * SEQ, NPROMPT_TOK = 32 * SEQ, NMEM = 256, DIN = 11264;
+constexpr int LDP = DIN + 64;
 constexpr int C_AQ = 0, C_AK = 1536, C_AV = 3072, C_AG = 4608, C_BQ = 5120, C_BK = 5632, C_BV = 6144, C_BG = 6656, C_MQ = 7168, C_MG = 7680, C_MERGE = 8192;
 constexpr float LOG2E = 1.4426950408889634f;
 constexpr float RMS_EPS = 1e-6f;
@@ -32,11 +33,11 @@
 constexpr size_t OFF_CTR = OFF_SSQ + (size_t)NTOK * 16 * 4;
 constexpr size_t OFF_PCNT = OFF_CTR + 16384;
 constexpr size_t OFF_DYN = OFF_PCNT + 384 * 64;
-DI constexpr size_t proj_bytes(int ch) { return (size_t)ch * SEQ * DIN * 2; }
+DI constexpr size_t proj_bytes(int ch) { return (size_t)ch * SEQ * LDP * 2; }
 DI constexpr size_t merged_bytes(int ch) { return (size_t)ch * SEQ * DM * 2; }
 DI constexpr size_t lse_bytes(int ch) { return (size_t)ch * SEQ * 24 * 4; }
 DI constexpr size_t hn_bytes(int ch) { return (size_t)ch * SEQ * DM * 2; }
-static size_t ws_needed(int ch) { return OFF_DYN + (size_t)ch * SEQ * DM * 2 + (size_t)ch * SEQ * DIN * 2 + (size_t)ch * SEQ * DM * 2 + (size_t)ch * SEQ * 24 * 4; }
+static size_t ws_needed(int ch) { return OFF_DYN + (size_t)ch * SEQ * DM * 2 + (size_t)ch * SEQ * LDP * 2 + (size_t)ch * SEQ * DM * 2 + (size_t)ch * SEQ * 24 * 4; }
 
 #ifndef PROBE
 #define PROBE 0
@@ -111,7 +112,7 @@
             for (int m = 0; m < 4; ++m)
 #pragma unroll
                 for (int bj = 0; bj < 2; ++bj) { const size_t row = (size_t)(row0 + ai * HALF + m * 16); const int col = col0 + bj * HALF;
-                    gw[m][bj] = *(const u32x4*)(proj + row * DIN + C_MERGE + u.z * DM + col);
+                    gw[m][bj] = *(const u32x4*)(proj + row * LDP + C_MERGE + u.z * DM + col);
                     ov[m][bj] = rmw ? *(const u32x4*)(merged + row * DM + col) : (u32x4){0u, 0u, 0u, 0u}; }
             asm volatile("" ::: "memory");
 #pragma unroll
@@ -323,54 +324,6 @@
     }
 }
 
-template <int D, class MaskA, class MaskB>
-DI void tile_compute2(const LAS unsigned char* krdA, LAS unsigned char* vrdA, const LAS unsigned char* krdB, LAS unsigned char* vrdB, const bf16x8 (&qf)[D / 16],
-                      const MaskA& maskA, const MaskB& maskB, f32x16 (&o)[D / 32], float& m, float& l) {
-    constexpr int NKS = D / 16, NDB = D / 32;
-    typedef float f32x8_t __attribute__((ext_vector_type(8)));
-    f32x16 sa, sb;
-#pragma unroll
-    for (int i = 0; i < 16; ++i) { sa[i] = 0.f; sb[i] = 0.f; }
-#pragma unroll
-    for (int ks = 0; ks < NKS; ++ks) { const bf16x8 ka = *(const LAS bf16x8*)(krdA + ks * 32), kb = *(const LAS bf16x8*)(krdB + ks * 32);
-        sa = MFMA32(ka, qf[ks], sa); sb = MFMA32(kb, qf[ks], sb); }
-    maskA(sa); maskB(sb);
-    float mx = fmaxf(fmaxf(sa[0], sa[1]), sa[2]);
-#pragma unroll
-    for (int i = 3; i < 15; i += 2) mx = fmaxf(fmaxf(mx, sa[i]), sa[i + 1]);
-    mx = fmaxf(fmaxf(mx, sa[15]), sb[0]);
-#pragma unroll
-    for (int i = 1; i < 15; i += 2) mx = fmaxf(fmaxf(mx, sb[i]), sb[i + 1]);
-    mx = fmaxf(mx, sb[15]);
-    mx = fmaxf(mx, __shfl_xor(mx, 32));
-    const float mn = fmaxf(m, mx);
-    if (__builtin_amdgcn_ballot_w64(mn > m) != 0ull) {
-        const float alpha = fexp2(m - mn); l *= alpha;
-#pragma unroll
-        for (int d = 0; d < NDB; ++d) o[d] = o[d] * alpha;
-    }
-    m = mn;
-    sa = sa - mn; sb = sb - mn;
-#pragma unroll
-    for (int i = 0; i < 16; ++i) { sa[i] = fexp2(sa[i]); sb[i] = fexp2(sb[i]); }
-    { const f32x16 t = sa + sb; const f32x8_t a8 = t.lo + t.hi; const f32x4 a4 = a8.lo + a8.hi; l += (a4[0] + a4[1]) + (a4[2] + a4[3]); }
-    u32x4 p0, p1, p2, p3;
-    p0.x = pk2(sa[0], sa[1]); p0.y = pk2(sa[2], sa[3]); p0.z = pk2(sa[4], sa[5]); p0.w = pk2(sa[6], sa[7]);
-    p1.x = pk2(sa[8], sa[9]); p1.y = pk2(sa[10], sa[11]); p1.z = pk2(sa[12], sa[13]); p1.w = pk2(sa[14], sa[15]);
-    p2.x = pk2(sb[0], sb[1]); p2.y = pk2(sb[2], sb[3]); p2.z = pk2(sb[4], sb[5]); p2.w = pk2(sb[6], sb[7]);
-    p3.x = pk2(sb[8], sb[9]); p3.y = pk2(sb[10], sb[11]); p3.z = pk2(sb[12], sb[13]); p3.w = pk2(sb[14], sb[15]);
-    const bf16x8 pa0 = __builtin_bit_cast(bf16x8, p0), pa1 = __builtin_bit_cast(bf16x8, p1), pb0 = __builtin_bit_cast(bf16x8, p2), pb1 = __builtin_bit_cast(bf16x8, p3);
-#pragma unroll
-    for (int d = 0; d < NDB; ++d) {
-        const s16x4 a0 = vtr(vrdA + d * 2048), a1 = vtr(vrdA + d * 2048 + 8 * 64), a2 = vtr(vrdA + d * 2048 + 16 * 64), a3 = vtr(vrdA + d * 2048 + 24 * 64);
-        const s16x4 b0 = vtr(vrdB + d * 2048), b1 = vtr(vrdB + d * 2048 + 8 * 64), b2 = vtr(vrdB + d * 2048 + 16 * 64), b3 = vtr(vrdB + d * 2048 + 24 * 64);
-        o[d] = MFMA32(__builtin_shufflevector(a0, a1, 0, 1, 2, 3, 4, 5, 6, 7), pa0, o[d]);
-        o[d] = MFMA32(__builtin_shufflevector(a2, a3, 0, 1, 2, 3, 4, 5, 6, 7), pa1, o[d]);
-        o[d] = MFMA32(__builtin_shufflevector(b0, b1, 0, 1, 2, 3, 4, 5, 6, 7), pb0, o[d]);
-        o[d] = MFMA32(__builtin_shufflevector(b2, b3, 0, 1, 2, 3, 4, 5, 6, 7), pb1, o[d]);
-    }
-}
-
 template <int D, class KTok, class MaskF>
 DI void attn_run(const bf16_t* qp, const bf16_t* kbase, const bf16_t* vbase, size_t pitch, int ntiles, const KTok& ktok, const MaskF& maskf,
                  LAS unsigned char* vimg, f32x16 (&o)[D / 32], float& m_out, float& l_out, const int lane) {
@@ -418,7 +371,7 @@
     const int lane = X.tid & 63, r = lane & 31, hi = lane >> 5;
     const int seq = u >> 8, rem = u & 255, h = rem >> 6, tile = rem & 63;
     const int tok = seq * SEQ + tile * 32 + r;
-    bf16_t* prow = X.proj + (size_t)tok * DIN;
+    bf16_t* prow = X.proj + (size_t)tok * LDP;
     const int gseq = chunk * X.ch + seq;
     const bf16_t* kb = X.memkv + (size_t)gseq * NMEM * DM + h * 128;
     f32x16 o[4]; float m, l;
@@ -447,7 +400,7 @@
     const int seq = u >> 9, rem = u & 511, h = rem >> 6, pt = rem & 63, rp = pt >> 2, cb = pt & 3;
     const int qr = 2 * rp + (r >> 4), qc = 16 * cb + (r & 15);
     const int tok = seq * SEQ + qr * 64 + qc;
-    bf16_t* prow = X.proj + (size_t)tok * DIN;
+    bf16_t* prow = X.proj + (size_t)tok * LDP;
     const int ra = 2 * rp - 4, rb = 2 * rp + 1 - 4;
     const int krlo = ra < 0 ? 0 : (ra > 24 ? 24 : ra), krhi = (rb < 0 ? 0 : (rb > 24 ? 24 : rb)) + 7;
     const int sc0 = 16 * cb - 8; const int kstart0 = sc0 < 0 ? 0 : (sc0 > 48 ? 48 : sc0); const int kstart = kstart0 > 32 ? 32 : kstart0;
@@ -457,13 +410,13 @@
     const float fl = (float)(4 * hi - lo) - 7.5f;
     const int dcb = kstart - qc + 15 + 16 + 4 * hi;
     const LAS float* rp_h = rpb_lds + h * (15 * 64);
-    const bf16_t* kb = X.proj + (size_t)seq * SEQ * DIN + C_BK + h * 64;
+    const bf16_t* kb = X.proj + (size_t)seq * SEQ * LDP + C_BK + h * 64;
     const float c1 = 0.125f * LOG2E;
     f32x16 o[2]; float m, l;
 #if PROBE == 8
-    const size_t bpitch = dry ? (size_t)64 : (size_t)DIN;
+    const size_t bpitch = dry ? (size_t)64 : (size_t)LDP;
 #else
-    const size_t bpitch = DIN;
+    const size_t bpitch = LDP;
 #endif
 #if PROBE == 9
     const int bnt = dry ? 1 : (krhi - krlo + 1);
@@ -500,13 +453,13 @@
     const int seq = u / 1536, rem = u - seq * 1536, g = rem >> 9, rem2 = rem & 511, h = rem2 >> 6, tt = rem2 & 63;
     const int sh = 2 * g, tpr = 64 >> sh, res = tt / tpr, tl = tt - res * tpr;
     const int tok = seq * SEQ + (((32 * tl + r) << sh) + res);
-    bf16_t* prow = X.proj + (size_t)tok * DIN;
+    bf16_t* prow = X.proj + (size_t)tok * LDP;
     const int jt0 = (tl - 2) < 0 ? 0 : (tl - 2), jt1 = (tl + 2) > (tpr - 1) ? (tpr - 1) : (tl + 2);
     const float slope = fexp2(-(float)(g * 8 + h + 1) * (1.0f / 3.0f));
     const float c1 = 0.125f * LOG2E, c2 = slope * (float)(1 << sh) * LOG2E;
-    const bf16_t* kb = X.proj + ((size_t)seq * SEQ + res) * DIN + C_AK + g * 512 + h * 64;
+    const bf16_t* kb = X.proj + ((size_t)seq * SEQ + res) * LDP + C_AK + g * 512 + h * 64;
     f32x16 o[2]; float m, l;
-    attn_run<64>(prow + C_AQ + g * 512 + h * 64, kb, kb + (C_AV - C_AK), (size_t)DIN, jt1 - jt0 + 1,
+    attn_run<64>(prow + C_AQ + g * 512 + h * 64, kb, kb + (C_AV - C_AK), (size_t)LDP, jt1 - jt0 + 1,
                  [jt0, sh](int t, int kk) { return (32 * (jt0 + t) + kk) << sh; },
                  [=](int t, f32x16& s) {
                      const int base = 32 * (jt0 + t - tl) - r;
@@ -604,18 +557,18 @@
 DI AUnit a_decode(int ub) { AUnit a; a.seq = ub / 192; const int rem = ub - a.seq * 192; a.g = rem >> 6; a.h = (rem & 63) >> 3; a.blk = rem & 7; return a; }
 DI void a_issue(const Ctx& X, const AUnit& a, int wave, int lkv, int lkey, int lc, int r, int hi, u32x4 (&L)[12], bf16x8 (&qn)[4]) {
     const int sh = 2 * a.g, T = 64 >> sh;
-    const bf16_t* base = X.proj + (size_t)a.seq * SEQ * DIN + (lkv ? C_AV : C_AK) + a.g * 512 + a.h * 64 + 8 * lc;
+    const bf16_t* base = X.proj + (size_t)a.seq * SEQ * LDP + (lkv ? C_AV : C_AK) + a.g * 512 + a.h * 64 + 8 * lc;
     const int res01 = (a.g == 0) ? 0 : (a.blk >> 1), qt0 = (a.g == 0) ? 8 * a.blk : 8 * (a.blk & 1);
 #pragma unroll
     for (int j = 0; j < 12; ++j) {
         int res_j, kt_j; bool valid;
         if (a.g < 2) { res_j = res01; kt_j = qt0 - 2 + j; valid = (kt_j >= 0) && (kt_j < T); }
         else { res_j = 2 * a.blk + (j >> 2); kt_j = j & 3; valid = (j < 8); }
-        if (valid) L[j] = *(const u32x4*)(base + (size_t)(((32 * kt_j + lkey) << sh) + res_j) * DIN);
+        if (valid) L[j] = *(const u32x4*)(base + (size_t)(((32 * kt_j + lkey) << sh) + res_j) * LDP);
         else L[j] = (u32x4){0u, 0u, 0u, 0u};
     }
     const int res_w = (a.g < 2) ? res01 : 2 * a.blk + (wave >> 2), qt_w = (a.g < 2) ? qt0 + wave : (wave & 3);
-    const bf16_t* qp = X.proj + ((size_t)a.seq * SEQ + (((32 * qt_w + r) << sh) + res_w)) * DIN + C_AQ + a.g * 512 + a.h * 64;
+    const bf16_t* qp = X.proj + ((size_t)a.seq * SEQ + (((32 * qt_w + r) << sh) + res_w)) * LDP + C_AQ + a.g * 512 + a.h * 64;
 #pragma unroll
     for (int ks = 0; ks < 4; ++ks) qn[ks] = *(const bf16x8*)(qp + 16 * ks + 8 * hi);
 }
@@ -678,7 +631,7 @@
         l += __shfl_xor(l, 32);
         const float inv = frcp(l);
         const int tok = a.seq * SEQ + (((32 * qt_w + r) << sh) + res_w);
-        bf16_t* prow = X.proj + (size_t)tok * DIN + C_AQ + a.g * 512 + a.h * 64;
+        bf16_t* prow = X.proj + (size_t)tok * LDP + C_AQ + a.g * 512 + a.h * 64;
 #pragma unroll
         for (int d = 0; d < 2; ++d)
 #pragma unroll
@@ -718,7 +671,7 @@
         __syncthreads();
         for (int rep = 0; rep < 2; ++rep) {
             const int tok = seq * SEQ + ((2 * pair + rep) * 8 + wave) * 32 + r;
-            bf16_t* prow = X.proj + (size_t)tok * DIN;
+            bf16_t* prow = X.proj + (size_t)tok * LDP;
             bf16x8 qf[8];
 #pragma unroll
             for (int ks = 0; ks < 8; ++ks) qf[ks] = *(const bf16x8*)(prow + C_MQ + h * 128 + 16 * ks + 8 * hi);
@@ -727,9 +680,11 @@
             for (int d = 0; d < 4; ++d)
 #pragma unroll
                 for (int i = 0; i < 16; ++i) o[d][i] = 0.f;
-            for (int t = 0; t < 8; t += 2) {
-                LAS unsigned char* sa_ = slots + t * M_SLOT; LAS unsigned char* sb_ = sa_ + M_SLOT;
-                tile_compute2<128>(sa_ + krd_off, sa_ + vrd_off, sb_ + krd_off, sb_ + vrd_off, qf, [c1](f32x16& s) { s = s * c1; }, [c1](f32x16& s) { s = s * c1; }, o, m, l);
+            for (int t = 0; t < 8; ++t) {
+                LAS unsigned char* sl = slots + t * M_SLOT;
+                tile_compute<128>(sl + krd_off, sl + vrd_off, qf, [c1](f32x16& s) {
+#pragma unroll
+                    for (int i = 0; i < 16; ++i) s[i] *= c1; }, o, m, l);
             }
             l += __shfl_xor(l, 32);
             const float inv = frcp(l);
@@ -771,16 +726,16 @@
     BUnit cu = b_decode(u);
     int pu = u, ptile = 0; BUnit pb = cu;
     u32x4 kk[2][4], vv[2][4];
-#define B_PF(J) do { if (pu < nB) { const bf16_t* _kb = X.proj + ((size_t)pb.seq * SEQ + (pb.krlo + ptile) * 64 + pb.kstart + vkey) * DIN + C_BK + pb.h * 64 + 8 * vc; \
-        _Pragma("unroll") for (int i = 0; i < 4; ++i) { kk[J][i] = *(const u32x4*)(_kb + (size_t)(8 * i) * DIN); vv[J][i] = *(const u32x4*)(_kb + (size_t)(8 * i) * DIN + (C_BV - C_BK)); } \
+#define B_PF(J) do { if (pu < nB) { const bf16_t* _kb = X.proj + ((size_t)pb.seq * SEQ + (pb.krlo + ptile) * 64 + pb.kstart + vkey) * LDP + C_BK + pb.h * 64 + 8 * vc; \
+        _Pragma("unroll") for (int i = 0; i < 4; ++i) { kk[J][i] = *(const u32x4*)(_kb + (size_t)(8 * i) * LDP); vv[J][i] = *(const u32x4*)(_kb + (size_t)(8 * i) * LDP + (C_BV - C_BK)); } \
         if (++ptile == pb.nt) { pu += nw; ptile = 0; if (pu < nB) pb = b_decode(pu); } } } while (0)
     B_PF(0); B_PF(1);
     bf16x8 qf[4], qn[4]; u32x2 gg[8];
     int qr, qc, dcb; float fl;
 #define B_LANE(b) do { qr = 2 * (b).rp + (r >> 4); qc = 16 * (b).cb + (r & 15); \
         const int _scq = (qc - 8) < 0 ? 0 : ((qc - 8) > 48 ? 48 : (qc - 8)); fl = (float)(4 * hi - (_scq - (b).kstart)) - 7.5f; dcb = (b).kstart - qc + 31 + 4 * hi; } while (0)
-#define B_PROW(b) (X.proj + ((size_t)(b).seq * SEQ + qr * 64 + qc) * DIN)
-#define B_Q(b, Q) do { const int _qr = 2 * (b).rp + (r >> 4), _qc = 16 * (b).cb + (r & 15); const bf16_t* _p = X.proj + ((size_t)(b).seq * SEQ + _qr * 64 + _qc) * DIN; \
+#define B_PROW(b) (X.proj + ((size_t)(b).seq * SEQ + qr * 64 + qc) * LDP)
+#define B_Q(b, Q) do { const int _qr = 2 * (b).rp + (r >> 4), _qc = 16 * (b).cb + (r & 15); const bf16_t* _p = X.proj + ((size_t)(b).seq * SEQ + _qr * 64 + _qc) * LDP; \
         _Pragma("unroll") for (int ks = 0; ks < 4; ++ks) Q[ks] = *(const bf16x8*)(_p + C_BQ + (b).h * 64 + 16 * ks + 8 * hi); } while (0)
 #define B_G(b) do { _Pragma("unroll") for (int d = 0; d < 2; ++d) _Pragma("unroll") for (int gq = 0; gq < 4; ++gq) gg[d * 4 + gq] = *(const u32x2*)(B_PROW(b) + C_BG + (b).h * 64 + 32 * d + 8 * gq + 4 * hi); } while (0)
     B_LANE(cu); B_Q(cu, qf); B_G(cu);
@@ -856,7 +811,7 @@
     for (int t0 = gw; t0 < ntok; t0 += 4 * nw) {
         u32x4 a[4], b[4], c[4], gt[4]; float l0[4], l1[4], l2[4];
 #pragma unroll
-        for (int u = 0; u < 4; ++u) { const int t = (t0 + u * nw < ntok) ? t0 + u * nw : t0; const bf16_t* prow = X.proj + (size_t)t * DIN;
+        for (int u = 0; u < 4; ++u) { const int t = (t0 + u * nw < ntok) ? t0 + u * nw : t0; const bf16_t* prow = X.proj + (size_t)t * LDP;
             l0[u] = X.lse[(size_t)t * 24 + h]; l1[u] = X.lse[(size_t)t * 24 + 8 + h]; l2[u] = X.lse[(size_t)t * 24 + 16 + h];
             a[u] = *(const u32x4*)(prow + 8 * lane); b[u] = *(const u32x4*)(prow + 512 + 8 * lane); c[u] = *(const u32x4*)(prow + 1024 + 8 * lane);
             gt[u] = *(const u32x4*)(prow + C_AG + 8 * lane); }
@@ -869,7 +824,7 @@
 #define CMB(f) pk2((w0 * bf_lo(a[u].f) + w1 * bf_lo(b[u].f) + w2 * bf_lo(c[u].f)) * siluf_(bf_lo(gt[u].f)), (w0 * bf_hi(a[u].f) + w1 * bf_hi(b[u].f) + w2 * bf_hi(c[u].f)) * siluf_(bf_hi(gt[u].f)))
             w.x = CMB(x); w.y = CMB(y); w.z = CMB(z); w.w = CMB(w);
 #undef CMB
-            if (t < ntok) *(u32x4*)(X.proj + (size_t)t * DIN + 8 * lane) = w; }
+            if (t < ntok) *(u32x4*)(X.proj + (size_t)t * LDP + 8 * lane) = w; }
     }
     if (chunk + 1 < nchunk) rms_tokens(X.in[0], X.in[1], X.in[4], X.hn, (chunk + 1) * ntok, ntok, gw, nw, X.tid);
 }
@@ -964,7 +919,7 @@
                     pg8::gemm_phase<pg8::EpiBf16, pg8::StaticOrder>(lds, g, S, E, X.tid);
                 }
                 pg8::Gemm g{X.hn, X.win_t, DM, DM, DM, 0, 0, 0, 0}; pg8::StaticOrder S; S.init(Mc, DIN, 1, X.G, X.bid, P1_WGM);
-                pg8::EpiBf16 E{X.proj, DIN};
+                pg8::EpiBf16 E{X.proj, LDP};
 #if PROBE == 1
                 for (int rep = 0; rep < 2; ++rep)
 #endif
@@ -978,7 +933,7 @@
             } else if (k == 2) {
                 phase_combine(X, chunk, nchunk);
             } else if (k == 3) {
-                pg8::Gemm g{X.proj, X.wp_t, 512, DIN, 512, C_AQ, C_BQ, C_MQ, (size_t)1024 * 512}; pg8::StaticOrder S; S.init(Mc, DM, 3, X.G, X.bid, 4);
+                pg8::Gemm g{X.proj, X.wp_t, 512, LDP, 512, C_AQ, C_BQ, C_MQ, (size_t)1024 * 512}; pg8::StaticOrder S; S.init(Mc, DM, 3, X.G, X.bid);
                 pg8::EpiGate E{X.proj, X.merged};
 #if PROBE == 6
                 { pg8::EpiBf16 E0{X.merged, DM}; pg8::gemm_phase<pg8::EpiBf16, pg8::StaticOrder>(lds, g, S, E0, X.tid); }
@@ -988,7 +943,7 @@
 #endif
                 pg8::gemm_phase<pg8::EpiGate, pg8::StaticOrder>(lds, g, S, E, X.tid);
             } else {
-                pg8::Gemm g{X.merged, X.wout_t, DM, DM, DM, 0, 0, 0, 0}; pg8::StaticOrder S; S.init(Mc, DM, 1, X.G, X.bid, 4);
+                pg8::Gemm g{X.merged, X.wout_t, DM, DM, DM, 0, 0, 0, 0}; pg8::StaticOrder S; S.init(Mc, DM, 1, X.G, X.bid);
                 pg8::EpiOut E{X.in[0], X.in[1], X.out, X.ssq, (unsigned*)(ws + OFF_PCNT), X.in[13], chunk * Mc, lds + 131072};
 #if PROBE == 4
                 for (int rep = 0; rep < 2; ++rep)
```

Result: no change. 3.946 ms, median of 2 (-1.6%).
